# Performance work log

Measured on AMD Instinct MI355X. Metric: run time of the kernel, lower is better.

## Reference

```python
"""Hybrid YOCO-style decoder trunk: gated linear attention (GLA) self-decoder layer(s), then multi-head latent attention (MLA) cross-decoder layer(s) that all read ONE shared compressed K/V built from the residual stream after the last GLA layer.

Every layer: [half-step SwiGLU] -> [token mixer] -> [half-step SwiGLU] (Conformer macaron). Every sub-layer uses sandwich RMSNorm plus adaLN shift/scale/gate from a per-sequence conditioning vector c.
Inputs: x (BATCH, SEQ, D_MODEL) float32, c (BATCH, D_MODEL) float32, positions (BATCH, SEQ) int32, plus parameters.
Output: (BATCH, SEQ, D_MODEL).
"""
import jax, jax.numpy as jnp
from jax import lax

D_MODEL = 1024
BATCH = 8
SEQ = 4096
DEPTH = 2

N_A_LAYERS = DEPTH // 2
N_B_LAYERS = DEPTH - N_A_LAYERS
N_SUBLAYERS = 3
GLA_HEADS = 4
GLA_DK = D_MODEL // 2 // GLA_HEADS
GLA_DV = D_MODEL // GLA_HEADS
GLA_GATE_RANK = 16
GLA_TAU = 16.0
GLA_CHUNK = 64
MLA_HEADS = 8
QK_NOPE = 128
QK_ROPE = 64
V_HEAD = 128
KV_LORA = 256
Q_LORA = 384
ROPE_THETA = 10000.0
Q_BLOCK = 128
D_FF = 2816
EPS = 1e-6
MAX_POS_OFFSET = 1024


def rmsnorm(x, g):
    xf = x.astype(jnp.float32)
    y = xf * lax.rsqrt(jnp.mean(xf * xf, axis=-1, keepdims=True) + EPS)
    return (y * g.astype(jnp.float32)).astype(x.dtype)


def swiglu(h, w_gu, w_down):
    gate, up = jnp.split(h @ w_gu, 2, axis=-1)
    return (jax.nn.silu(gate) * up) @ w_down


def sublayer(x, shift, scale, gate, g_pre, g_post, fn, res_weight):
    h = rmsnorm(x, g_pre) * (1 + scale[:, None, :]) + shift[:, None, :]
    return x + res_weight * gate[:, None, :] * rmsnorm(fn(h), g_post)


def rope_tables(positions):
    inv_freq = ROPE_THETA ** (-jnp.arange(0, QK_ROPE, 2, dtype=jnp.float32) / QK_ROPE)
    ang = positions.astype(jnp.float32)[..., None] * inv_freq
    return jnp.cos(ang), jnp.sin(ang)


def apply_rope(x, cos, sin):
    cos = cos.astype(x.dtype)
    sin = sin.astype(x.dtype)
    x1, x2 = jnp.split(x, 2, axis=-1)
    return jnp.concatenate([x1 * cos - x2 * sin, x1 * sin + x2 * cos], axis=-1)


def gla_chunked(q, k, v, log_a):
    '''Causal gated linear attention, S_t = diag(a_t) S_{t-1} + k_t^T v_t, o_t = q_t S_t.
    q, k, log_a: (B, S, H, DK); v: (B, S, H, DV). Chunkwise: intra-chunk quadratic, inter-chunk state scan.'''
    B, S, H, DK = q.shape
    C = GLA_CHUNK
    N = S // C
    f32 = jnp.float32

    def chunks(t):
        return t.astype(f32).reshape(B, N, C, H, t.shape[-1]).transpose(0, 3, 1, 2, 4)

    q, k, v, log_a = chunks(q) * DK ** -0.5, chunks(k), chunks(v), chunks(log_a)
    b = jnp.cumsum(log_a, axis=3)
    b_last = b[:, :, :, -1:, :]
    q_dec = q * jnp.exp(b)
    k_dec = k * jnp.exp(-b)
    causal = jnp.tril(jnp.ones((C, C), dtype=bool))
    att = jnp.where(causal, jnp.einsum('bhnid,bhnjd->bhnij', q_dec, k_dec), 0.0)
    o_intra = jnp.einsum('bhnij,bhnjv->bhniv', att, v)
    upd = jnp.einsum('bhncd,bhncv->bhndv', k * jnp.exp(b_last - b), v)
    decay = jnp.exp(b_last[:, :, :, 0, :])

    def step(state, inp):
        dec, u = inp
        return dec[..., None] * state + u, state

    s0 = jnp.zeros((B, H, DK, v.shape[-1]), f32)
    _, states = lax.scan(step, s0, (jnp.moveaxis(decay, 2, 0), jnp.moveaxis(upd, 2, 0)))
    states = jnp.moveaxis(states, 0, 2)
    o = o_intra + jnp.einsum('bhncd,bhndv->bhncv', q_dec, states)
    return o.transpose(0, 2, 3, 1, 4).reshape(B, S, H, v.shape[-1])


def gla_mixer(h, w_in, w_gate_up, b_gate, g_out, w_out):
    B, S, _ = h.shape
    kd = GLA_HEADS * GLA_DK
    vd = GLA_HEADS * GLA_DV
    q, k, v, g_low, r = jnp.split(h @ w_in, [kd, 2 * kd, 2 * kd + vd, 2 * kd + vd + GLA_GATE_RANK], axis=-1)
    log_a = jax.nn.log_sigmoid((g_low @ w_gate_up + b_gate).astype(jnp.float32)) / GLA_TAU
    o = gla_chunked(q.reshape(B, S, GLA_HEADS, GLA_DK), k.reshape(B, S, GLA_HEADS, GLA_DK),
                    v.reshape(B, S, GLA_HEADS, GLA_DV), log_a.reshape(B, S, GLA_HEADS, GLA_DK))
    o = rmsnorm(o, g_out).astype(h.dtype).reshape(B, S, vd)
    return (o * jax.nn.silu(r)) @ w_out


def mla_shared_kv(h, w_kv_a, g_kv, w_kv_b, cos, sin):
    '''Shared key/value side of MLA: compressed latent, per-head keys/values, decoupled rotary key.'''
    B, S, _ = h.shape
    c_kv, k_pe = jnp.split(h @ w_kv_a, [KV_LORA], axis=-1)
    c_kv = rmsnorm(c_kv, g_kv)
    k_rope = apply_rope(k_pe, cos, sin)
    kv = (c_kv @ w_kv_b).reshape(B, S, MLA_HEADS, QK_NOPE + V_HEAD)
    k_nope, v = jnp.split(kv, [QK_NOPE], axis=-1)
    return k_nope, k_rope, v


def mla_mixer(h, k_nope, k_rope, v, w_dq, g_q, w_uq, w_out, cos, sin):
    B, S, _ = h.shape
    c_q = rmsnorm(h @ w_dq, g_q)
    q = (c_q @ w_uq).reshape(B, S, MLA_HEADS, QK_NOPE + QK_ROPE)
    q_nope, q_rope = jnp.split(q, [QK_NOPE], axis=-1)
    q_rope = apply_rope(q_rope, cos[:, :, None, :], sin[:, :, None, :])
    scale = (QK_NOPE + QK_ROPE) ** -0.5
    nb = S // Q_BLOCK
    qn_blocks = q_nope.reshape(B, nb, Q_BLOCK, MLA_HEADS, QK_NOPE).transpose(1, 0, 2, 3, 4)
    qr_blocks = q_rope.reshape(B, nb, Q_BLOCK, MLA_HEADS, QK_ROPE).transpose(1, 0, 2, 3, 4)
    key_pos = jnp.arange(S)
    neg = jnp.finfo(jnp.float32).min

    def attend(args):
        qn, qr, blk = args
        s = (jnp.einsum('bqhd,bkhd->bhqk', qn, k_nope) +
             jnp.einsum('bqhr,bkr->bhqk', qr, k_rope)).astype(jnp.float32) * scale
        q_pos = blk * Q_BLOCK + jnp.arange(Q_BLOCK)
        s = jnp.where(key_pos[None, :] <= q_pos[:, None], s, neg)
        p = jax.nn.softmax(s, axis=-1).astype(v.dtype)
        return jnp.einsum('bhqk,bkhv->bqhv', p, v)

    o = lax.map(attend, (qn_blocks, qr_blocks, jnp.arange(nb)))
    o = o.transpose(1, 0, 2, 3, 4).reshape(B, S, MLA_HEADS * V_HEAD)
    return o @ w_out


def setup_inputs(seed: int = 0) -> dict:
    key = jax.random.key(seed)
    ks = jax.random.split(key, 24)
    D = D_MODEL
    f32 = jnp.float32

    def w(k, shape, fan_in):
        return jax.random.normal(k, shape, f32) * fan_in ** -0.5

    def gain(k, shape):
        return 1.0 + 0.1 * jax.random.normal(k, shape, f32)

    def bias(k, shape):
        return 0.01 * jax.random.normal(k, shape, f32)

    gla_in_cols = 2 * GLA_HEADS * GLA_DK + 2 * GLA_HEADS * GLA_DV + GLA_GATE_RANK
    offsets = jax.random.randint(ks[2], (BATCH, 1), 0, MAX_POS_OFFSET, dtype=jnp.int32)
    return {
        'x': jax.random.normal(ks[0], (BATCH, SEQ, D), f32),
        'c': jax.random.normal(ks[1], (BATCH, D), f32),
        'positions': offsets + jnp.arange(SEQ, dtype=jnp.int32)[None, :],
        'cond_w': w(ks[3], (DEPTH, D, 3 * N_SUBLAYERS * D), D),
        'cond_b': bias(ks[4], (DEPTH, 3 * N_SUBLAYERS * D)),
        'norm_g': gain(ks[5], (DEPTH, N_SUBLAYERS, 2, D)),
        'ffn_w_gu': w(ks[6], (DEPTH, 2, D, 2 * D_FF), D),
        'ffn_w_down': w(ks[7], (DEPTH, 2, D_FF, D), D_FF),
        'gla_w_in': w(ks[8], (N_A_LAYERS, D, gla_in_cols), D),
        'gla_w_gate_up': w(ks[9], (N_A_LAYERS, GLA_GATE_RANK, GLA_HEADS * GLA_DK), GLA_GATE_RANK),
        'gla_b_gate': 0.1 * jax.random.normal(ks[10], (N_A_LAYERS, GLA_HEADS * GLA_DK), f32),
        'gla_g_out': gain(ks[11], (N_A_LAYERS, GLA_DV)),
        'gla_w_out': w(ks[12], (N_A_LAYERS, GLA_HEADS * GLA_DV, D), GLA_HEADS * GLA_DV),
        'kv_g_in': gain(ks[13], (D,)),
        'kv_cond_w': w(ks[14], (D, 2 * D), D),
        'kv_cond_b': bias(ks[15], (2 * D,)),
        'mla_w_kv_a': w(ks[16], (D, KV_LORA + QK_ROPE), D),
        'mla_g_kv': gain(ks[17], (KV_LORA,)),
        'mla_w_kv_b': w(ks[18], (KV_LORA, MLA_HEADS * (QK_NOPE + V_HEAD)), KV_LORA),
        'mla_w_dq': w(ks[19], (N_B_LAYERS, D, Q_LORA), D),
        'mla_g_q': gain(ks[20], (N_B_LAYERS, Q_LORA)),
        'mla_w_uq': w(ks[21], (N_B_LAYERS, Q_LORA, MLA_HEADS * (QK_NOPE + QK_ROPE)), Q_LORA),
        'mla_w_out': w(ks[22], (N_B_LAYERS, MLA_HEADS * V_HEAD, D), MLA_HEADS * V_HEAD),
    }


def reference(x, c, positions, cond_w, cond_b, norm_g, ffn_w_gu, ffn_w_down,
              gla_w_in, gla_w_gate_up, gla_b_gate, gla_g_out, gla_w_out,
              kv_g_in, kv_cond_w, kv_cond_b, mla_w_kv_a, mla_g_kv, mla_w_kv_b,
              mla_w_dq, mla_g_q, mla_w_uq, mla_w_out):
    cos, sin = rope_tables(positions)
    c_act = jax.nn.silu(c)
    k_nope = k_rope = v_shared = None
    for layer in range(DEPTH):
        mods = jnp.split(c_act @ cond_w[layer] + cond_b[layer], 3 * N_SUBLAYERS, axis=-1)
        g = norm_g[layer]
        x = sublayer(x, mods[0], mods[1], mods[2], g[0, 0], g[0, 1],
                     lambda h: swiglu(h, ffn_w_gu[layer, 0], ffn_w_down[layer, 0]), 0.5)
        if layer < N_A_LAYERS:
            i = layer
            x = sublayer(x, mods[3], mods[4], mods[5], g[1, 0], g[1, 1],
                         lambda h: gla_mixer(h, gla_w_in[i], gla_w_gate_up[i], gla_b_gate[i],
                                             gla_g_out[i], gla_w_out[i]), 1.0)
        else:
            i = layer - N_A_LAYERS
            x = sublayer(x, mods[3], mods[4], mods[5], g[1, 0], g[1, 1],
                         lambda h: mla_mixer(h, k_nope, k_rope, v_shared, mla_w_dq[i], mla_g_q[i],
                                             mla_w_uq[i], mla_w_out[i], cos, sin), 1.0)
        x = sublayer(x, mods[6], mods[7], mods[8], g[2, 0], g[2, 1],
                     lambda h: swiglu(h, ffn_w_gu[layer, 1], ffn_w_down[layer, 1]), 0.5)
        if layer == N_A_LAYERS - 1:
            kv_shift, kv_scale = jnp.split(c_act @ kv_cond_w + kv_cond_b, 2, axis=-1)
            h_kv = rmsnorm(x, kv_g_in) * (1 + kv_scale[:, None, :]) + kv_shift[:, None, :]
            k_nope, k_rope, v_shared = mla_shared_kv(h_kv, mla_w_kv_a, mla_g_kv, mla_w_kv_b, cos, sin)
    return x
```

## Files before the change

kernel.hip:

```cpp
#include <hip/hip_runtime.h>
#include <hip/hip_cooperative_groups.h>
#include <cstdio>
namespace cg = cooperative_groups;

#define LAS __attribute__((address_space(3)))
#define DI __device__ __forceinline__
typedef unsigned short bf16_t;
typedef short bf16x8 __attribute__((ext_vector_type(8)));
typedef float f32x2 __attribute__((ext_vector_type(2)));
typedef float f32x4 __attribute__((ext_vector_type(4)));
typedef float f32x16 __attribute__((ext_vector_type(16)));
typedef unsigned u32x2 __attribute__((ext_vector_type(2)));
typedef unsigned u32x4 __attribute__((ext_vector_type(4)));
typedef __bf16 bf16v2 __attribute__((ext_vector_type(2)));

#ifndef MULTI_LAUNCH
#define MULTI_LAUNCH 0
#endif
#ifndef DUP_MASK
#define DUP_MASK 0u
#endif

constexpr int T = 32768, D = 1024, SEQ = 4096, NB = 8, DFF = 2816;
constexpr int NTHREADS = 512;
constexpr int LDS_BYTES = 131072 + 16;
constexpr float EPS = 1e-6f;
constexpr int NPH = 27;

constexpr size_t SZ_WGU = (size_t)5632 * 1024 * 2, SZ_WDN = (size_t)1024 * 2816 * 2, SZ_WGIN = (size_t)3328 * 1024 * 2;
constexpr size_t OFF_WGU = 0;
constexpr size_t OFF_WDN = OFF_WGU + SZ_WGU;
constexpr size_t OFF_WGIN = OFF_WDN + SZ_WDN;
constexpr size_t OFF_WGOUT = OFF_WGIN + SZ_WGIN;
constexpr size_t OFF_WKVA = OFF_WGOUT + (size_t)1024 * 1024 * 2;
constexpr size_t OFF_WKVB = OFF_WKVA + (size_t)512 * 1024 * 2;
constexpr size_t OFF_WDQ = OFF_WKVB + (size_t)2048 * 256 * 2;
constexpr size_t OFF_WUQ = OFF_WDQ + (size_t)512 * 1024 * 2;
constexpr size_t OFF_WMOUT = OFF_WUQ + (size_t)1536 * 384 * 2;
constexpr size_t OFF_MODS = OFF_WMOUT + (size_t)1024 * 1024 * 2;
constexpr size_t OFF_KVMODS = OFF_MODS + (size_t)2 * 8 * 9216 * 4;
constexpr size_t OFF_COS = OFF_KVMODS + (size_t)8 * 2048 * 4;
constexpr size_t OFF_SIN = OFF_COS + (size_t)T * 32 * 4;
constexpr size_t OFF_GLOW = OFF_SIN + (size_t)T * 32 * 4;
constexpr size_t OFF_CKVN = OFF_GLOW + (size_t)T * 16 * 4;
constexpr size_t OFF_KROPE = OFF_CKVN + (size_t)T * 256 * 2;
constexpr size_t OFF_H = OFF_KROPE + (size_t)T * 64 * 2;
constexpr size_t OFF_Y = OFF_H + (size_t)T * 1024 * 2;
constexpr size_t OFF_BIG = OFF_Y + (size_t)T * 1024 * 4;
constexpr size_t SZ_BIG = (size_t)T * 2048 * 2 + (size_t)T * 1536 * 2;
constexpr size_t OFF_BAR = OFF_BIG + SZ_BIG;
constexpr size_t WS_END = OFF_BAR + 16384;
static_assert(WS_END <= (size_t)536870912, "workspace");
static_assert(SZ_BIG >= (size_t)T * 3328 * 2 && SZ_BIG >= (size_t)T * 2816 * 2, "big");

struct Prm {
    const float* x; const float* c; const int* pos; const float* cond_w; const float* cond_b; const float* norm_g;
    const float* ffn_gu; const float* ffn_dn; const float* gla_w_in; const float* gla_w_gate_up; const float* gla_b_gate;
    const float* gla_g_out; const float* gla_w_out; const float* kv_g_in; const float* kv_cond_w; const float* kv_cond_b;
    const float* w_kv_a; const float* g_kv; const float* w_kv_b; const float* w_dq; const float* g_q; const float* w_uq; const float* w_mout;
    float* out; unsigned char* ws; int ph_lo, ph_hi;
};

DI float bf2f(unsigned short b) { return __uint_as_float(((unsigned)b) << 16); }
DI unsigned pk2(float lo, float hi) { f32x2 v = {lo, hi}; bf16v2 b = __builtin_convertvector(v, bf16v2); return __builtin_bit_cast(unsigned, b); }
DI bf16_t f2bf(float f) { return (bf16_t)(pk2(f, 0.f) & 0xffffu); }
DI float lo_f(unsigned u) { return __uint_as_float(u << 16); }
DI float hi_f(unsigned u) { return __uint_as_float(u & 0xffff0000u); }
DI float wave_sum(float v) {
#pragma unroll
    for (int o = 32; o > 0; o >>= 1) v += __shfl_xor(v, o);
    return v;
}
DI float silu_f(float v) { return v / (1.f + __expf(-v)); }
DI int crow(int reg, int hf) { return (reg & 3) + 8 * (reg >> 2) + 4 * hf; }
DI int lthread() { int t = threadIdx.x; asm volatile("" : "+v"(t)); return t; }
DI int lblock() { int t = blockIdx.x; asm volatile("" : "+s"(t)); return t; }
#define MFMA32(a, b, c) __builtin_amdgcn_mfma_f32_32x32x16_bf16((a), (b), (c), 0, 0, 0)

namespace pg8 {
constexpr int BM = 256, BK = 64, HALF = 128, HTB = HALF * BK * 2, STAGE_BYTES = 8 * HTB, NXCD = 8, WGM = 8;
DI int lds_byte(int r, int c) { const int st = (r >> 4) * 2 + (c >> 5), rr = r & 15, cc = c & 31, ob = rr * 64 + cc * 2; return st * 1024 + (ob ^ (((ob >> 9) & 1) << 5)); }
DI void stage_rc(int b, int& R, int& C) { const int st = b / 1024, sb = b % 1024, swz = sb ^ (((sb >> 9) & 1) << 5); R = (st >> 1) * 16 + swz / 64; C = (st & 1) * 32 + (swz % 64) / 2; }
DI int perm32(int rho) { const int n = rho >> 4, i = rho & 15; return 8 * (i >> 2) + 4 * n + (i & 3); }

struct Unit { int pm, pn; };
struct Gemm { const bf16_t* A; const bf16_t* Bt; int M, N, K; };

struct StaticOrder {
    int nM, nN, nwg, G, c;
    DI void init(int M, int N, int G_, int c_) { nM = M / BM; nN = N / BM; nwg = nM * nN; G = G_; c = c_; }
    DI bool next(int i, Unit& u) const {
        const long L = (long)i * G + c; if (L >= nwg) return false;
        int wgid = (int)L; { const int q = nwg / NXCD, r = nwg % NXCD, xcd = wgid % NXCD, off = wgid / NXCD; wgid = (xcd < r ? xcd * (q + 1) : r * (q + 1) + (xcd - r) * q) + off; }
        const int nig = WGM * nN, gid = wgid / nig, fm = gid * WGM, gsz = (nM - fm) < WGM ? (nM - fm) : WGM;
        u.pm = fm + ((wgid % nig) % gsz); u.pn = (wgid % nig) / gsz; return true;
    }
};

struct EpiF32 {
    static constexpr bool PERM = false;
    float* C; int ldc;
    DI void operator()(const f32x4 (&acc)[2][2][4][2], const Unit& u, int wr, int wc, int fr, int fq) const {
        const int row0 = u.pm * BM + wr * 64 + fr, col0 = u.pn * BM + wc * 32 + 4 * fq;
#pragma unroll
        for (int ai = 0; ai < 2; ++ai)
#pragma unroll
            for (int m = 0; m < 4; ++m) { float* rowp = C + (size_t)(row0 + ai * HALF + m * 16) * ldc + col0;
#pragma unroll
                for (int bj = 0; bj < 2; ++bj)
#pragma unroll
                    for (int n = 0; n < 2; ++n) *(f32x4*)(rowp + bj * HALF + n * 16) = acc[ai][bj][m][n]; }
    }
};
struct EpiBf16 {
    static constexpr bool PERM = true;
    bf16_t* O; int ldc; float* glow; int glow_pn;
    DI void operator()(const f32x4 (&acc)[2][2][4][2], const Unit& u, int wr, int wc, int fr, int fq) const {
        const int row0 = u.pm * BM + wr * 64 + fr, col0 = u.pn * BM + wc * 32 + 8 * fq;
        const bool gl = (glow != nullptr) && (u.pn == glow_pn) && (wc == 0) && (fq < 2);
#pragma unroll
        for (int ai = 0; ai < 2; ++ai)
#pragma unroll
            for (int m = 0; m < 4; ++m) { const int row = row0 + ai * HALF + m * 16; bf16_t* rowp = O + (size_t)row * ldc + col0;
#pragma unroll
                for (int bj = 0; bj < 2; ++bj) { const f32x4 v0 = acc[ai][bj][m][0], v1 = acc[ai][bj][m][1];
                    u32x4 pk; pk[0] = pk2(v0[0], v0[1]); pk[1] = pk2(v0[2], v0[3]); pk[2] = pk2(v1[0], v1[1]); pk[3] = pk2(v1[2], v1[3]);
                    *(u32x4*)(rowp + bj * HALF) = pk;
                    if (bj == 0 && gl) { *(f32x4*)(glow + (size_t)row * 16 + 8 * fq) = v0; *(f32x4*)(glow + (size_t)row * 16 + 8 * fq + 4) = v1; } } }
    }
};
struct EpiSwiglu {
    static constexpr bool PERM = true;
    bf16_t* O;
    DI void operator()(const f32x4 (&acc)[2][2][4][2], const Unit& u, int wr, int wc, int fr, int fq) const {
        const int row0 = u.pm * BM + wr * 64 + fr, col0 = u.pn * HALF + wc * 32 + 8 * fq;
#pragma unroll
        for (int ai = 0; ai < 2; ++ai)
#pragma unroll
            for (int m = 0; m < 4; ++m) { bf16_t* rowp = O + (size_t)(row0 + ai * HALF + m * 16) * DFF + col0;
                const f32x4 g0 = acc[ai][0][m][0], g1 = acc[ai][0][m][1], u0 = acc[ai][1][m][0], u1 = acc[ai][1][m][1];
                u32x4 pk;
                pk[0] = pk2(silu_f(g0[0]) * u0[0], silu_f(g0[1]) * u0[1]); pk[1] = pk2(silu_f(g0[2]) * u0[2], silu_f(g0[3]) * u0[3]);
                pk[2] = pk2(silu_f(g1[0]) * u1[0], silu_f(g1[1]) * u1[1]); pk[3] = pk2(silu_f(g1[2]) * u1[2], silu_f(g1[3]) * u1[3]);
                *(u32x4*)rowp = pk; }
    }
};

template <class Epi>
DI void gemm_phase(LAS unsigned char* lds, const Gemm g, const StaticOrder& S, const Epi& E) {
    const int tid = lthread(), wid = __builtin_amdgcn_readfirstlane(tid >> 6), lane = tid & 63, wr = wid >> 2, wc = wid & 3, fr = lane & 15, fq = lane >> 4;
    const int K = g.K, nt = K / BK;
    unsigned voffA[2], voffB[2];
#pragma unroll
    for (int i = 0; i < 2; ++i) { int R, C; stage_rc(tid * 16 + i * 8192, R, C); const int Rb = Epi::PERM ? ((R & ~31) + perm32(R & 31)) : R;
        voffA[i] = (unsigned)(R * K + C) * 2u; voffB[i] = (unsigned)(Rb * K + C) * 2u; }
    const size_t kstep = (size_t)(BK * 2);
    const size_t hstep = (size_t)HALF * K * 2;
    const size_t tstep = 2 * hstep;
    const unsigned ldsw = (unsigned)wid * 1024u;
    const int aoff = lds_byte(wr * 64 + fr, fq * 8), boff = lds_byte(wc * 32 + fr, fq * 8);
#define PG8_SA(b, h) (((b) * 2 + (h)) * HTB)
#define PG8_SB(b, h) ((4 + (b) * 2 + (h)) * HTB)
#define PG8_STAGE(bufoff, gbase, voff) do { _Pragma("unroll") for (int _i = 0; _i < 2; ++_i) \
        __builtin_amdgcn_global_load_lds((const unsigned*)((const char*)(gbase) + (voff)[_i]), (LAS unsigned*)(lds + (bufoff) + ldsw + _i * 8192), 16, 0, 0); } while (0)
#define PG8_LDA(dst, b, h) do { _Pragma("unroll") for (int m = 0; m < 4; ++m) _Pragma("unroll") for (int k = 0; k < 2; ++k) dst[m][k] = *(const LAS bf16x8*)(lds + PG8_SA(b, h) + aoff + m * 2048 + k * 1024); } while (0)
#define PG8_LDB(dst, b, h) do { _Pragma("unroll") for (int n = 0; n < 2; ++n) _Pragma("unroll") for (int k = 0; k < 2; ++k) dst[n][k] = *(const LAS bf16x8*)(lds + PG8_SB(b, h) + boff + n * 2048 + k * 1024); } while (0)
#define PG8_MMA(ai, bj, At, Bt) do { __builtin_amdgcn_s_setprio(1); _Pragma("unroll") for (int m = 0; m < 4; ++m) _Pragma("unroll") for (int n = 0; n < 2; ++n) _Pragma("unroll") for (int k = 0; k < 2; ++k) \
        acc[ai][bj][m][n] = __builtin_amdgcn_mfma_f32_16x16x32_bf16(Bt[n][k], At[m][k], acc[ai][bj][m][n], 0, 0, 0); __builtin_amdgcn_s_setprio(0); } while (0)
#define PG8_WAIT_V(n) asm volatile("s_waitcnt vmcnt(" #n ")" ::: "memory")
#define PG8_WAIT_L(n) asm volatile("s_waitcnt lgkmcnt(" #n ")" ::: "memory")
#define PG8_BAR __builtin_amdgcn_s_barrier()
#define PG8_SCHED __builtin_amdgcn_sched_barrier(0)
    Unit cur, nxt; int ui = 0;
    if (!S.next(0, cur)) return;
    f32x4 acc[2][2][4][2];
#pragma unroll
    for (int a = 0; a < 2; ++a)
#pragma unroll
        for (int b = 0; b < 2; ++b)
#pragma unroll
            for (int m = 0; m < 4; ++m)
#pragma unroll
                for (int n = 0; n < 2; ++n) acc[a][b][m][n] = (f32x4){0.f, 0.f, 0.f, 0.f};
    bf16x8 At[4][2], B0[2][2], B1[2][2];
    const char* cA = (const char*)g.A + (size_t)cur.pm * tstep; const char* cB = (const char*)g.Bt + (size_t)cur.pn * tstep;
    PG8_STAGE(PG8_SB(0, 0), cB, voffB); PG8_STAGE(PG8_SA(0, 0), cA, voffA); PG8_STAGE(PG8_SB(0, 1), cB + hstep, voffB); PG8_STAGE(PG8_SA(0, 1), cA + hstep, voffA);
    if (wr == 1) PG8_BAR;
    PG8_WAIT_V(4); PG8_BAR;
    PG8_STAGE(PG8_SB(1, 0), cB + kstep, voffB); PG8_STAGE(PG8_SA(1, 0), cA + kstep, voffA); PG8_STAGE(PG8_SB(1, 1), cB + hstep + kstep, voffB);
    PG8_WAIT_V(6); PG8_BAR;
    for (;;) {
        const bool has_next = S.next(ui + 1, nxt);
        const char* nA = has_next ? (const char*)g.A + (size_t)nxt.pm * tstep : cA; const char* nB = has_next ? (const char*)g.Bt + (size_t)nxt.pn * tstep : cB;
        for (int t = 0; t < nt; t += 2) {
            const bool last = (t == nt - 2);
            const char* a1 = cA + (size_t)(t + 1) * kstep;
            const char* a2 = last ? nA : cA + (size_t)(t + 2) * kstep; const char* b2 = last ? nB : cB + (size_t)(t + 2) * kstep;
            const char* a3 = a2 + kstep; const char* b3 = b2 + kstep;
            PG8_LDB(B0, 0, 0); PG8_SCHED; PG8_LDA(At, 0, 0); PG8_STAGE(PG8_SA(1, 1), a1 + hstep, voffA);
            PG8_WAIT_L(8); PG8_BAR; PG8_WAIT_L(0); PG8_MMA(0, 0, At, B0); PG8_BAR; PG8_SCHED;
            PG8_LDB(B1, 0, 1); PG8_STAGE(PG8_SB(0, 0), b2, voffB);
            PG8_BAR; PG8_WAIT_L(0); PG8_MMA(0, 1, At, B1); PG8_BAR;
            PG8_LDA(At, 0, 1); PG8_STAGE(PG8_SA(0, 0), a2, voffA);
            PG8_BAR; PG8_WAIT_L(0); PG8_MMA(1, 0, At, B0); PG8_BAR; PG8_SCHED;
            PG8_STAGE(PG8_SB(0, 1), b2 + hstep, voffB);
            PG8_WAIT_V(6); PG8_BAR; PG8_MMA(1, 1, At, B1); PG8_BAR;
            PG8_LDB(B0, 1, 0); PG8_SCHED; PG8_LDA(At, 1, 0); PG8_STAGE(PG8_SA(0, 1), a2 + hstep, voffA);
            PG8_WAIT_L(8); PG8_BAR; PG8_WAIT_L(0); PG8_MMA(0, 0, At, B0); PG8_BAR; PG8_SCHED;
            PG8_LDB(B1, 1, 1); PG8_STAGE(PG8_SB(1, 0), b3, voffB);
            PG8_BAR; PG8_WAIT_L(0); PG8_MMA(0, 1, At, B1); PG8_BAR;
            PG8_LDA(At, 1, 1); PG8_STAGE(PG8_SA(1, 0), a3, voffA);
            PG8_BAR; PG8_WAIT_L(0); PG8_MMA(1, 0, At, B0); PG8_BAR; PG8_SCHED;
            PG8_STAGE(PG8_SB(1, 1), b3 + hstep, voffB);
            PG8_WAIT_V(6); PG8_BAR; PG8_MMA(1, 1, At, B1); PG8_BAR;
        }
        E(acc, cur, wr, wc, fr, fq);
        if (!has_next) break;
#pragma unroll
        for (int a = 0; a < 2; ++a)
#pragma unroll
            for (int b = 0; b < 2; ++b)
#pragma unroll
                for (int m = 0; m < 4; ++m)
#pragma unroll
                    for (int n = 0; n < 2; ++n) acc[a][b][m][n] = (f32x4){0.f, 0.f, 0.f, 0.f};
        cur = nxt; cA = nA; cB = nB; ++ui;
    }
    PG8_WAIT_V(0);
    if (wr == 0) PG8_BAR;
    PG8_BAR;
#undef PG8_SA
#undef PG8_SB
#undef PG8_STAGE
#undef PG8_LDA
#undef PG8_LDB
#undef PG8_MMA
#undef PG8_WAIT_V
#undef PG8_WAIT_L
#undef PG8_BAR
#undef PG8_SCHED
}
}

enum { WM_ID = 0, WM_GU, WM_GIN, WM_LIM320, WM_LIM384 };
DI int wmap(int mode, int r) {
    switch (mode) {
        case WM_GU: { const int t = r >> 8, w = r & 255; return w < 128 ? t * 128 + w : DFF + t * 128 + (w - 128); }
        case WM_GIN: return r < 2048 ? r : (r < 3072 ? r + 16 : (r < 3088 ? r - 1024 : -1));
        case WM_LIM320: return r < 320 ? r : -1;
        case WM_LIM384: return r < 384 ? r : -1;
        default: return r;
    }
}
DI void convert_w(LAS unsigned char* lds, const float* __restrict__ src, int K, int N, bf16_t* __restrict__ dst, int Nd, int mode) {
    LAS float* tile = (LAS float*)lds;
    const int tid = lthread(), ntk = K >> 6, ntiles = (Nd >> 6) * ntk;
    for (int t = lblock(); t < ntiles; t += gridDim.x) {
        const int r0 = (t / ntk) << 6, k0 = (t % ntk) << 6;
        { const int j = tid & 63, i0 = tid >> 6; const int n = wmap(mode, r0 + j);
#pragma unroll
          for (int ii = 0; ii < 8; ++ii) { const int i = i0 + ii * 8; tile[i * 65 + j] = (n >= 0) ? src[(size_t)(k0 + i) * N + n] : 0.f; } }
        __syncthreads();
        { const int i = tid & 63, j0 = tid >> 6;
#pragma unroll
          for (int jj = 0; jj < 8; ++jj) { const int j = j0 + jj * 8; dst[(size_t)(r0 + j) * K + k0 + i] = f2bf(tile[i * 65 + j]); } }
        __syncthreads();
    }
}
DI void convert_ffn(LAS unsigned char* lds, const Prm& p, int l, int f) {
    const int idx = l * 2 + f;
    convert_w(lds, p.ffn_gu + (size_t)idx * 1024 * 5632, 1024, 5632, (bf16_t*)(p.ws + OFF_WGU), 5632, WM_GU);
    convert_w(lds, p.ffn_dn + (size_t)idx * 2816 * 1024, 2816, 1024, (bf16_t*)(p.ws + OFF_WDN), 1024, WM_ID);
}

DI void mods_phase(LAS unsigned char* lds, const Prm& p) {
    LAS float* cact = (LAS float*)lds;
    LAS float* red = (LAS float*)(lds + 32768);
    const int tid = lthread();
    for (int i = tid; i < 8192; i += NTHREADS) cact[i] = silu_f(p.c[i]);
    __syncthreads();
    float* mods = (float*)(p.ws + OFF_MODS); float* kvm = (float*)(p.ws + OFF_KVMODS);
    for (int item = lblock(); item < 320; item += gridDim.x) {
        const int col0 = item * 64;
        const float* W; int N, cc; const float* bias; float* out; int obs;
        if (col0 < 18432) { const int l = col0 / 9216; cc = col0 - l * 9216; W = p.cond_w + (size_t)l * 1024 * 9216; N = 9216; bias = p.cond_b + l * 9216; out = mods + (size_t)l * 8 * 9216; obs = 9216; }
        else { cc = col0 - 18432; W = p.kv_cond_w; N = 2048; bias = p.kv_cond_b; out = kvm; obs = 2048; }
        const int j = tid & 63, kg = tid >> 6;
        float a0 = 0.f, a1 = 0.f, a2 = 0.f, a3 = 0.f, a4 = 0.f, a5 = 0.f, a6 = 0.f, a7 = 0.f;
        const float* wp = W + (size_t)(kg * 128) * N + cc + j;
#pragma unroll 4
        for (int k = 0; k < 128; ++k) { const float w = wp[(size_t)k * N]; const int kk = kg * 128 + k;
            a0 += cact[kk] * w; a1 += cact[1024 + kk] * w; a2 += cact[2048 + kk] * w; a3 += cact[3072 + kk] * w;
            a4 += cact[4096 + kk] * w; a5 += cact[5120 + kk] * w; a6 += cact[6144 + kk] * w; a7 += cact[7168 + kk] * w; }
        red[(kg * 8 + 0) * 64 + j] = a0; red[(kg * 8 + 1) * 64 + j] = a1; red[(kg * 8 + 2) * 64 + j] = a2; red[(kg * 8 + 3) * 64 + j] = a3;
        red[(kg * 8 + 4) * 64 + j] = a4; red[(kg * 8 + 5) * 64 + j] = a5; red[(kg * 8 + 6) * 64 + j] = a6; red[(kg * 8 + 7) * 64 + j] = a7;
        __syncthreads();
        { const int b = tid >> 6; float s = bias[cc + j];
#pragma unroll
          for (int q = 0; q < 8; ++q) s += red[(q * 8 + b) * 64 + j];
          out[(size_t)b * obs + cc + j] = s; }
        __syncthreads();
    }
}
DI void rope_tables(const Prm& p) {
    float* COS = (float*)(p.ws + OFF_COS); float* SIN = (float*)(p.ws + OFF_SIN);
    const int gt = lblock() * NTHREADS + lthread(), nth = gridDim.x * NTHREADS;
    for (int idx = gt; idx < T * 32; idx += nth) {
        const int t = idx >> 5, i = idx & 31;
        const float inv = powf(10000.f, -(float)(2 * i) / 64.f);
        const float ang = (float)p.pos[t] * inv;
        COS[idx] = cosf(ang); SIN[idx] = sinf(ang);
    }
}

struct RowP {
    const float* xin; const float* y; float* xout; float rw; const float* gate; int gate_bs; const float* g_post;
    const float* g1; const float* sh1; const float* sc1; int bs1; bf16_t* h1;
    const float* g2; const float* sh2; const float* sc2; int bs2; bf16_t* h2;
};
DI void rowwise_phase(const RowP& a) {
    const int tidx_ = lthread(); const int lane = tidx_ & 63, gw = lblock() * 8 + (tidx_ >> 6), nw = gridDim.x * 8;
    for (int row = gw; row < T; row += nw) {
        const int b = row >> 12;
        f32x4 xv[4];
#pragma unroll
        for (int i = 0; i < 4; ++i) xv[i] = *(const f32x4*)(a.xin + (size_t)row * D + i * 256 + lane * 4);
        if (a.y) {
            f32x4 yv[4]; float ss = 0.f;
#pragma unroll
            for (int i = 0; i < 4; ++i) { yv[i] = *(const f32x4*)(a.y + (size_t)row * D + i * 256 + lane * 4);
                ss += yv[i][0] * yv[i][0] + yv[i][1] * yv[i][1] + yv[i][2] * yv[i][2] + yv[i][3] * yv[i][3]; }
            ss = wave_sum(ss);
            const float rstd = rsqrtf(ss * (1.f / D) + EPS) * a.rw;
#pragma unroll
            for (int i = 0; i < 4; ++i) { const int col = i * 256 + lane * 4;
                const f32x4 gt = *(const f32x4*)(a.gate + (size_t)b * a.gate_bs + col), gp = *(const f32x4*)(a.g_post + col);
                xv[i] = xv[i] + gt * (yv[i] * rstd) * gp;
                *(f32x4*)(a.xout + (size_t)row * D + col) = xv[i]; }
        }
        if (a.h1) {
            float ss = 0.f;
#pragma unroll
            for (int i = 0; i < 4; ++i) ss += xv[i][0] * xv[i][0] + xv[i][1] * xv[i][1] + xv[i][2] * xv[i][2] + xv[i][3] * xv[i][3];
            ss = wave_sum(ss);
            const float rstd = rsqrtf(ss * (1.f / D) + EPS);
#pragma unroll
            for (int i = 0; i < 4; ++i) { const int col = i * 256 + lane * 4;
                const f32x4 g = *(const f32x4*)(a.g1 + col), sc = *(const f32x4*)(a.sc1 + (size_t)b * a.bs1 + col), sh = *(const f32x4*)(a.sh1 + (size_t)b * a.bs1 + col);
                const f32x4 hv = (xv[i] * rstd) * g * (sc + 1.f) + sh;
                u32x2 pk; pk[0] = pk2(hv[0], hv[1]); pk[1] = pk2(hv[2], hv[3]);
                *(u32x2*)(a.h1 + (size_t)row * D + col) = pk; }
            if (a.h2) {
#pragma unroll
                for (int i = 0; i < 4; ++i) { const int col = i * 256 + lane * 4;
                    const f32x4 g = *(const f32x4*)(a.g2 + col), sc = *(const f32x4*)(a.sc2 + (size_t)b * a.bs2 + col), sh = *(const f32x4*)(a.sh2 + (size_t)b * a.bs2 + col);
                    const f32x4 hv = (xv[i] * rstd) * g * (sc + 1.f) + sh;
                    u32x2 pk; pk[0] = pk2(hv[0], hv[1]); pk[1] = pk2(hv[2], hv[3]);
                    *(u32x2*)(a.h2 + (size_t)row * D + col) = pk; }
            }
        }
    }
}

DI void ckv_phase(const Prm& p) {
    const float* raw = (const float*)(p.ws + OFF_Y); bf16_t* ckvn = (bf16_t*)(p.ws + OFF_CKVN); bf16_t* krope = (bf16_t*)(p.ws + OFF_KROPE);
    const float* COS = (const float*)(p.ws + OFF_COS); const float* SIN = (const float*)(p.ws + OFF_SIN);
    const int tidx_ = lthread(); const int lane = tidx_ & 63, gw = lblock() * 8 + (tidx_ >> 6), nw = gridDim.x * 8;
    for (int row = gw; row < T; row += nw) {
        const f32x4 v = *(const f32x4*)(raw + (size_t)row * 512 + lane * 4);
        float ss = wave_sum(v[0] * v[0] + v[1] * v[1] + v[2] * v[2] + v[3] * v[3]);
        const float rstd = rsqrtf(ss * (1.f / 256.f) + EPS);
        const f32x4 g = *(const f32x4*)(p.g_kv + lane * 4);
        u32x2 pk; pk[0] = pk2(v[0] * rstd * g[0], v[1] * rstd * g[1]); pk[1] = pk2(v[2] * rstd * g[2], v[3] * rstd * g[3]);
        *(u32x2*)(ckvn + (size_t)row * 256 + lane * 4) = pk;
        if (lane < 32) {
            const float x1 = raw[(size_t)row * 512 + 256 + lane], x2 = raw[(size_t)row * 512 + 288 + lane];
            const float c = COS[(size_t)row * 32 + lane], s = SIN[(size_t)row * 32 + lane];
            krope[(size_t)row * 64 + lane] = f2bf(x1 * c - x2 * s);
            krope[(size_t)row * 64 + 32 + lane] = f2bf(x1 * s + x2 * c);
        }
    }
}
DI void cq_phase(const Prm& p) {
    const float* raw = (const float*)(p.ws + OFF_Y); bf16_t* cqn = (bf16_t*)(p.ws + OFF_Y + (size_t)T * 512 * 4);
    const int tidx_ = lthread(); const int lane = tidx_ & 63, gw = lblock() * 8 + (tidx_ >> 6), nw = gridDim.x * 8;
    for (int row = gw; row < T; row += nw) {
        f32x2 v[3]; float ss = 0.f;
#pragma unroll
        for (int i = 0; i < 3; ++i) { v[i] = *(const f32x2*)(raw + (size_t)row * 512 + i * 128 + lane * 2); ss += v[i][0] * v[i][0] + v[i][1] * v[i][1]; }
        ss = wave_sum(ss);
        const float rstd = rsqrtf(ss * (1.f / 384.f) + EPS);
#pragma unroll
        for (int i = 0; i < 3; ++i) { const f32x2 g = *(const f32x2*)(p.g_q + i * 128 + lane * 2);
            *(unsigned*)(cqn + (size_t)row * 384 + i * 128 + lane * 2) = pk2(v[i][0] * rstd * g[0], v[i][1] * rstd * g[1]); }
    }
}
DI void gla_gate_phase(const Prm& p) {
    const float* og = (const float*)(p.ws + OFF_Y); const bf16_t* proj = (const bf16_t*)(p.ws + OFF_BIG); bf16_t* hout = (bf16_t*)(p.ws + OFF_H);
    const int tidx_ = lthread(); const int lane = tidx_ & 63, gw = lblock() * 8 + (tidx_ >> 6), nw = gridDim.x * 8;
    for (int row = gw; row < T; row += nw) {
        f32x4 v[4]; float ss = 0.f;
#pragma unroll
        for (int i = 0; i < 4; ++i) { v[i] = *(const f32x4*)(og + (size_t)row * D + lane * 16 + i * 4); ss += v[i][0] * v[i][0] + v[i][1] * v[i][1] + v[i][2] * v[i][2] + v[i][3] * v[i][3]; }
#pragma unroll
        for (int o = 8; o > 0; o >>= 1) ss += __shfl_xor(ss, o);
        const float rstd = rsqrtf(ss * (1.f / 256.f) + EPS);
        const u32x4 r0 = *(const u32x4*)(proj + (size_t)row * 3328 + 2048 + lane * 16), r1 = *(const u32x4*)(proj + (size_t)row * 3328 + 2048 + lane * 16 + 8);
        const int gc = (lane & 15) * 16;
        u32x4 o0, o1;
#pragma unroll
        for (int i = 0; i < 4; ++i) {
            const f32x4 g = *(const f32x4*)(p.gla_g_out + gc + i * 4);
            const unsigned ra = (i < 2) ? r0[2 * i] : r1[2 * (i - 2)], rb = (i < 2) ? r0[2 * i + 1] : r1[2 * (i - 2) + 1];
            const float e0 = v[i][0] * rstd * g[0] * silu_f(lo_f(ra)), e1 = v[i][1] * rstd * g[1] * silu_f(hi_f(ra));
            const float e2 = v[i][2] * rstd * g[2] * silu_f(lo_f(rb)), e3 = v[i][3] * rstd * g[3] * silu_f(hi_f(rb));
            if (i < 2) { o0[2 * i] = pk2(e0, e1); o0[2 * i + 1] = pk2(e2, e3); } else { o1[2 * (i - 2)] = pk2(e0, e1); o1[2 * (i - 2) + 1] = pk2(e2, e3); }
        }
        *(u32x4*)(hout + (size_t)row * D + lane * 16) = o0; *(u32x4*)(hout + (size_t)row * D + lane * 16 + 8) = o1;
    }
}

DI void gla_phase(LAS unsigned char* lds, const Prm& p) {
    const int tid = lthread(), wid = __builtin_amdgcn_readfirstlane(tid >> 6), lane = tid & 63, r = lane & 31, hf = lane >> 5;
    LAS float* GL = (LAS float*)(lds);
    LAS float* LA = (LAS float*)(lds + 4096);
    LAS float* SEG = (LAS float*)(lds + 36864);
    LAS float* BL = (LAS float*)(lds + 38912);
    LAS unsigned char* QD = lds + 39424;
    LAS unsigned char* KD = lds + 56832;
    LAS unsigned char* KUT = lds + 74240;
    LAS unsigned char* VTs = lds + 92672;
    LAS unsigned char* ATT = lds + 97280;
    LAS unsigned char* ST = lds + 106496;
    const bf16_t* proj = (const bf16_t*)(p.ws + OFF_BIG); const float* glow = (const float*)(p.ws + OFF_GLOW); float* og = (float*)(p.ws + OFF_Y);
    const float qscale = 0.08838834764831845f;
    for (int item = lblock(); item < 256; item += gridDim.x) {
        const int b = item >> 5, h = (item >> 3) & 3, sl = item & 7;
        const int seg = tid >> 7, c = tid & 127;
        float wg[16];
#pragma unroll
        for (int q = 0; q < 16; ++q) wg[q] = p.gla_w_gate_up[q * 512 + h * 128 + c];
        const float bg = p.gla_b_gate[h * 128 + c];
        for (int i = tid; i < 32 * 136 / 2; i += NTHREADS) ((LAS unsigned*)ST)[i] = 0u;
        f32x16 Sacc;
#pragma unroll
        for (int q = 0; q < 16; ++q) Sacc[q] = 0.f;
        __syncthreads();
        const size_t tok0 = (size_t)b * SEQ;
        u32x4 qraw[2], kraw[2], vraw; f32x4 glraw;
        const int qrow0 = tid >> 4, qc8 = tid & 15;
        const int vrow = tid >> 2, vc8 = tid & 3;
#define GLA_LOAD(n_) do { const size_t t0_ = tok0 + (size_t)(n_) * 64; \
        _Pragma("unroll") for (int it = 0; it < 2; ++it) { const bf16_t* rp = proj + (t0_ + qrow0 + 32 * it) * 3328 + h * 128 + qc8 * 8; qraw[it] = *(const u32x4*)rp; kraw[it] = *(const u32x4*)(rp + 512); } \
        if (tid < 256) { vraw = *(const u32x4*)(proj + (t0_ + vrow) * 3328 + 1024 + h * 256 + sl * 32 + vc8 * 8); glraw = *(const f32x4*)(glow + (t0_ + vrow) * 16 + vc8 * 4); } } while (0)
        GLA_LOAD(0);
        for (int n = 0; n < 64; ++n) {
            const size_t t0 = tok0 + (size_t)n * 64;
            if (tid < 256) *(LAS f32x4*)(GL + vrow * 16 + vc8 * 4) = glraw;
            __syncthreads();
            float bs[16]; float run = 0.f;
#pragma unroll
            for (int i = 0; i < 16; ++i) { const int row = seg * 16 + i; float z = bg;
                const f32x4 g0 = *(const LAS f32x4*)(GL + row * 16), g1 = *(const LAS f32x4*)(GL + row * 16 + 4), g2 = *(const LAS f32x4*)(GL + row * 16 + 8), g3 = *(const LAS f32x4*)(GL + row * 16 + 12);
                z += g0[0] * wg[0] + g0[1] * wg[1] + g0[2] * wg[2] + g0[3] * wg[3] + g1[0] * wg[4] + g1[1] * wg[5] + g1[2] * wg[6] + g1[3] * wg[7]
                   + g2[0] * wg[8] + g2[1] * wg[9] + g2[2] * wg[10] + g2[3] * wg[11] + g3[0] * wg[12] + g3[1] * wg[13] + g3[2] * wg[14] + g3[3] * wg[15];
                const float ls = fminf(z, 0.f) - log1pf(expf(-fabsf(z)));
                run += ls * 0.0625f; bs[i] = run; }
            SEG[seg * 128 + c] = run;
            __syncthreads();
            { float off = 0.f;
#pragma unroll
              for (int s = 0; s < 3; ++s) off += (s < seg) ? SEG[s * 128 + c] : 0.f;
#pragma unroll
              for (int i = 0; i < 16; ++i) LA[(seg * 16 + i) * 128 + c] = bs[i] + off;
              if (seg == 3) BL[c] = bs[15] + off; }
            __syncthreads();
#pragma unroll
            for (int it = 0; it < 2; ++it) { const int row = qrow0 + 32 * it;
                const f32x4 b0 = *(const LAS f32x4*)(LA + row * 128 + qc8 * 8), b1 = *(const LAS f32x4*)(LA + row * 128 + qc8 * 8 + 4);
                const f32x4 l0 = *(const LAS f32x4*)(BL + qc8 * 8), l1 = *(const LAS f32x4*)(BL + qc8 * 8 + 4);
                u32x4 qd, kd;
#pragma unroll
                for (int j2 = 0; j2 < 4; ++j2) {
                    const float ba = (j2 < 2) ? b0[2 * j2] : b1[2 * (j2 - 2)], bb = (j2 < 2) ? b0[2 * j2 + 1] : b1[2 * (j2 - 2) + 1];
                    const float la_ = (j2 < 2) ? l0[2 * j2] : l1[2 * (j2 - 2)], lb_ = (j2 < 2) ? l0[2 * j2 + 1] : l1[2 * (j2 - 2) + 1];
                    const float qa = lo_f(qraw[it][j2]), qb = hi_f(qraw[it][j2]), ka = lo_f(kraw[it][j2]), kb = hi_f(kraw[it][j2]);
                    qd[j2] = pk2(qa * qscale * __expf(ba), qb * qscale * __expf(bb));
                    kd[j2] = pk2(ka * __expf(-ba), kb * __expf(-bb));
                    *(LAS bf16_t*)(KUT + ((qc8 * 8 + 2 * j2) * 72 + row) * 2) = f2bf(ka * __expf(la_ - ba));
                    *(LAS bf16_t*)(KUT + ((qc8 * 8 + 2 * j2 + 1) * 72 + row) * 2) = f2bf(kb * __expf(lb_ - bb));
                }
                *(LAS u32x4*)(QD + (row * 136 + qc8 * 8) * 2) = qd; *(LAS u32x4*)(KD + (row * 136 + qc8 * 8) * 2) = kd; }
            if (tid < 256) {
#pragma unroll
                for (int j2 = 0; j2 < 4; ++j2) {
                    *(LAS bf16_t*)(VTs + ((vc8 * 8 + 2 * j2) * 72 + vrow) * 2) = (bf16_t)(vraw[j2] & 0xffffu);
                    *(LAS bf16_t*)(VTs + ((vc8 * 8 + 2 * j2 + 1) * 72 + vrow) * 2) = (bf16_t)(vraw[j2] >> 16); }
            }
            if (n < 63) GLA_LOAD(n + 1);
            __syncthreads();
            if (wid < 4) {
                const int ti = wid >> 1, tj = wid & 1;
                f32x16 acc;
#pragma unroll
                for (int q = 0; q < 16; ++q) acc[q] = 0.f;
                if (tj <= ti) {
#pragma unroll
                    for (int ks = 0; ks < 8; ++ks) {
                        const bf16x8 a = *(const LAS bf16x8*)(QD + ((32 * ti + r) * 136 + ks * 16 + 8 * hf) * 2);
                        const bf16x8 bb = *(const LAS bf16x8*)(KD + ((32 * tj + r) * 136 + ks * 16 + 8 * hf) * 2);
                        acc = MFMA32(a, bb, acc); }
                }
#pragma unroll
                for (int q = 0; q < 16; ++q) { const int i = 32 * ti + crow(q, hf), j = 32 * tj + r;
                    const float v = (j <= i) ? acc[q] : 0.f;
                    *(LAS bf16_t*)(ATT + (i * 72 + j) * 2) = f2bf(v); }
            } else {
                const int dt = wid - 4;
#pragma unroll
                for (int q = 0; q < 16; ++q) Sacc[q] *= __expf(BL[32 * dt + crow(q, hf)]);
#pragma unroll
                for (int ks = 0; ks < 4; ++ks) {
                    const bf16x8 a = *(const LAS bf16x8*)(KUT + ((32 * dt + r) * 72 + ks * 16 + 8 * hf) * 2);
                    const bf16x8 bb = *(const LAS bf16x8*)(VTs + (r * 72 + ks * 16 + 8 * hf) * 2);
                    Sacc = MFMA32(a, bb, Sacc); }
            }
            __syncthreads();
            if (wid < 2) {
                const int ti = wid;
                f32x16 acc;
#pragma unroll
                for (int q = 0; q < 16; ++q) acc[q] = 0.f;
#pragma unroll
                for (int ks = 0; ks < 4; ++ks) {
                    const bf16x8 a = *(const LAS bf16x8*)(ATT + ((32 * ti + r) * 72 + ks * 16 + 8 * hf) * 2);
                    const bf16x8 bb = *(const LAS bf16x8*)(VTs + (r * 72 + ks * 16 + 8 * hf) * 2);
                    acc = MFMA32(a, bb, acc); }
#pragma unroll
                for (int ks = 0; ks < 8; ++ks) {
                    const bf16x8 a = *(const LAS bf16x8*)(QD + ((32 * ti + r) * 136 + ks * 16 + 8 * hf) * 2);
                    const bf16x8 bb = *(const LAS bf16x8*)(ST + (r * 136 + ks * 16 + 8 * hf) * 2);
                    acc = MFMA32(a, bb, acc); }
#pragma unroll
                for (int q = 0; q < 16; ++q) og[(t0 + 32 * ti + crow(q, hf)) * D + h * 256 + sl * 32 + r] = acc[q];
            }
            __syncthreads();
            if (wid >= 4) {
                const int dt = wid - 4;
#pragma unroll
                for (int g = 0; g < 4; ++g) { u32x2 pk; pk[0] = pk2(Sacc[4 * g], Sacc[4 * g + 1]); pk[1] = pk2(Sacc[4 * g + 2], Sacc[4 * g + 3]);
                    *(LAS u32x2*)(ST + (r * 136 + 32 * dt + 8 * g + 4 * hf) * 2) = pk; }
            }
        }
#undef GLA_LOAD
        __syncthreads();
    }
}

DI void attn_phase(LAS unsigned char* lds, const Prm& p) {
    const int tid = lthread(), wid = __builtin_amdgcn_readfirstlane(tid >> 6), lane = tid & 63, r = lane & 31, hf = lane >> 5;
    constexpr int KT_STRIDE = 400, KT_BYTES = 64 * KT_STRIDE, VT_STRIDE = 144, VT_BYTES = 128 * VT_STRIDE;
    LAS unsigned char* KT = lds;
    LAS unsigned char* VT = lds + 2 * KT_BYTES;
    const bf16_t* Q = (const bf16_t*)(p.ws + OFF_BIG + (size_t)T * 2048 * 2); const bf16_t* KV = (const bf16_t*)(p.ws + OFF_BIG);
    const bf16_t* KR = (const bf16_t*)(p.ws + OFF_KROPE); bf16_t* AO = (bf16_t*)(p.ws + OFF_H);
    const float* COS = (const float*)(p.ws + OFF_COS); const float* SIN = (const float*)(p.ws + OFF_SIN);
    const float SC = 0.07216878364870322f * 1.4426950408889634f;
    for (int it = lblock(); it < 1024; it += gridDim.x) {
        const int pass = it >> 8, blk = it & 255, bh = blk & 63, g = blk >> 6;
        const int qt = (pass == 0) ? g : (pass == 1) ? 7 - g : (pass == 2) ? 8 + g : 15 - g;
        const int b = bh >> 3, h = bh & 7, q0 = qt * 256;
        const size_t tok0 = (size_t)b * SEQ;
        const int qpos = q0 + 32 * wid + r;
        const size_t qrow = tok0 + qpos;
        bf16x8 qf[12];
        { const bf16_t* qp = Q + qrow * 1536 + h * 192 + 8 * hf;
#pragma unroll
          for (int ks = 0; ks < 12; ++ks) qf[ks] = *(const bf16x8*)(qp + ks * 16);
#pragma unroll
          for (int pr = 0; pr < 2; ++pr) {
              const int i0 = 16 * pr + 8 * hf;
              const f32x4 c0 = *(const f32x4*)(COS + qrow * 32 + i0), c1 = *(const f32x4*)(COS + qrow * 32 + i0 + 4);
              const f32x4 s0 = *(const f32x4*)(SIN + qrow * 32 + i0), s1 = *(const f32x4*)(SIN + qrow * 32 + i0 + 4);
              bf16x8 x1v = qf[8 + pr], x2v = qf[10 + pr], o1, o2;
#pragma unroll
              for (int j = 0; j < 8; ++j) { const float cc = (j < 4) ? c0[j & 3] : c1[j & 3], ss = (j < 4) ? s0[j & 3] : s1[j & 3];
                  const float x1 = bf2f((unsigned short)x1v[j]), x2 = bf2f((unsigned short)x2v[j]);
                  o1[j] = (short)f2bf(x1 * cc - x2 * ss); o2[j] = (short)f2bf(x1 * ss + x2 * cc); }
              qf[8 + pr] = o1; qf[10 + pr] = o2; } }
        float m = -1e30f, l = 0.f;
        f32x16 O[4];
#pragma unroll
        for (int d = 0; d < 4; ++d)
#pragma unroll
            for (int q = 0; q < 16; ++q) O[d][q] = 0.f;
        const int nkt = 4 * (qt + 1);
        u32x4 kraw[3], vraw[2];
        const int kkey = tid >> 4, kc8 = tid & 15;
        const int rkey = tid >> 3, rc8 = tid & 7;
        const int vp = tid >> 4, vc8 = tid & 15;
        const int vrd0 = r * VT_STRIDE + 8 * ((hf) ^ (r >> 3)), vrd1 = r * VT_STRIDE + 8 * ((2 + hf) ^ (r >> 3));
const unsigned offk0 = (unsigned)(kkey * 2048 + kc8 * 8), offk1 = offk0 + 32u * 2048u, offr = (unsigned)(rkey * 64 + rc8 * 8);
        const unsigned offv0 = (unsigned)(2 * vp * 2048 + 128 + vc8 * 8), offv1 = offv0 + 2048u;
        const bf16_t* kvb0 = KV + tok0 * 2048 + h * 256; const bf16_t* krb0 = KR + tok0 * 64;
#define ATT_LOAD(kt_) do { const bf16_t* kvb_ = kvb0 + (size_t)(kt_) * 64 * 2048; const bf16_t* krb_ = krb0 + (size_t)(kt_) * 64 * 64; \
        kraw[0] = *(const u32x4*)(kvb_ + offk0); kraw[1] = *(const u32x4*)(kvb_ + offk1); \
        kraw[2] = *(const u32x4*)(krb_ + offr); \
        vraw[0] = *(const u32x4*)(kvb_ + offv0); vraw[1] = *(const u32x4*)(kvb_ + offv1); } while (0)
#define ATT_STORE(buf_) do { LAS unsigned char* kt_ = KT + (buf_) * KT_BYTES; LAS unsigned char* vt_ = VT + (buf_) * VT_BYTES; \
        *(LAS u32x4*)(kt_ + kkey * KT_STRIDE + kc8 * 16) = kraw[0]; *(LAS u32x4*)(kt_ + (kkey + 32) * KT_STRIDE + kc8 * 16) = kraw[1]; \
        *(LAS u32x4*)(kt_ + rkey * KT_STRIDE + 256 + rc8 * 16) = kraw[2]; \
        _Pragma("unroll") for (int j2 = 0; j2 < 4; ++j2) { \
            const unsigned lo_ = (vraw[0][j2] & 0xffffu) | (vraw[1][j2] << 16), hi_ = (vraw[0][j2] >> 16) | (vraw[1][j2] & 0xffff0000u); \
            *(LAS unsigned*)(vt_ + (vc8 * 8 + 2 * j2) * VT_STRIDE + 4 * (vp ^ (2 * vc8))) = lo_; \
            *(LAS unsigned*)(vt_ + (vc8 * 8 + 2 * j2 + 1) * VT_STRIDE + 4 * (vp ^ (2 * vc8))) = hi_; } } while (0)
        ATT_LOAD(0); ATT_STORE(0);
        __syncthreads();
        for (int kt = 0; kt < nkt; ++kt) {
            const int cur = kt & 1;
            const bool more = (kt + 1 < nkt);
            if (more) ATT_LOAD(kt + 1);
            const int kbase = kt * 64;
            if (kbase <= q0 + 32 * wid + 31) {
                const LAS unsigned char* ktb = KT + cur * KT_BYTES; const LAS unsigned char* vtb = VT + cur * VT_BYTES;
                f32x16 s0, s1;
#pragma unroll
                for (int q = 0; q < 16; ++q) { s0[q] = 0.f; s1[q] = 0.f; }
#pragma unroll
                for (int ks = 0; ks < 12; ++ks) {
                    const bf16x8 a0 = *(const LAS bf16x8*)(ktb + r * KT_STRIDE + ks * 32 + 16 * hf);
                    const bf16x8 a1 = *(const LAS bf16x8*)(ktb + (32 + r) * KT_STRIDE + ks * 32 + 16 * hf);
                    s0 = MFMA32(a0, qf[ks], s0); s1 = MFMA32(a1, qf[ks], s1);
                    }
                const bool diag = (kbase + 63 > q0 + 32 * wid);
                float mx = -1e30f;
#pragma unroll
                for (int q = 0; q < 16; ++q) {
                    float v0 = s0[q] * SC, v1 = s1[q] * SC;
                    if (diag) { const int key = kbase + crow(q, hf); if (key > qpos) v0 = -1e30f; if (key + 32 > qpos) v1 = -1e30f; }
                    s0[q] = v0; s1[q] = v1; mx = fmaxf(mx, fmaxf(v0, v1)); }
                mx = fmaxf(mx, __shfl_xor(mx, 32));
                const float mn = fmaxf(m, mx), alpha = __builtin_amdgcn_exp2f(m - mn);
                m = mn;
                float ls = 0.f;
#pragma unroll
                for (int q = 0; q < 16; ++q) { s0[q] = __builtin_amdgcn_exp2f(s0[q] - mn); s1[q] = __builtin_amdgcn_exp2f(s1[q] - mn); ls += s0[q] + s1[q]; }
                l = l * alpha + ls;
#pragma unroll
                for (int d = 0; d < 4; ++d)
#pragma unroll
                    for (int q = 0; q < 16; ++q) O[d][q] *= alpha;
                bf16x8 pb[2][2];
#pragma unroll
                for (int s = 0; s < 2; ++s) {
                    u32x4 t0, t1;
#pragma unroll
                    for (int j2 = 0; j2 < 4; ++j2) { t0[j2] = pk2(s0[8 * s + 2 * j2], s0[8 * s + 2 * j2 + 1]); t1[j2] = pk2(s1[8 * s + 2 * j2], s1[8 * s + 2 * j2 + 1]); }
                    pb[0][s] = __builtin_bit_cast(bf16x8, t0); pb[1][s] = __builtin_bit_cast(bf16x8, t1); }
#pragma unroll
                for (int d = 0; d < 4; ++d) {
#pragma unroll
                    for (int ksub = 0; ksub < 2; ++ksub)
#pragma unroll
                        for (int s = 0; s < 2; ++s) {
                            const int imm = d * 32 * VT_STRIDE + 32 * (((2 * ksub + s) ^ d) & 3);
                            const u32x2 lo = *(const LAS u32x2*)(vtb + vrd0 + imm);
                            const u32x2 hi = *(const LAS u32x2*)(vtb + vrd1 + imm);
                            u32x4 av; av[0] = lo[0]; av[1] = lo[1]; av[2] = hi[0]; av[3] = hi[1];
                            O[d] = MFMA32(__builtin_bit_cast(bf16x8, av), pb[ksub][s], O[d]); }
                }
            }
            if (more) ATT_STORE(cur ^ 1);
            __syncthreads();
        }
#undef ATT_LOAD
#undef ATT_STORE
        l += __shfl_xor(l, 32);
        const float inv = 1.f / l;
#pragma unroll
        for (int d = 0; d < 4; ++d)
#pragma unroll
            for (int g4 = 0; g4 < 4; ++g4) { u32x2 pk; pk[0] = pk2(O[d][4 * g4] * inv, O[d][4 * g4 + 1] * inv); pk[1] = pk2(O[d][4 * g4 + 2] * inv, O[d][4 * g4 + 3] * inv);
                *(u32x2*)(AO + qrow * D + h * 128 + 32 * d + 8 * g4 + 4 * hf) = pk; }
    }
}


#define XB_TMO      128
#define XB_XCNT(j)  (256  + 64 * (j))
#define XB_XSUB(j)  (1280 + 64 * (j))
#define XB_XGEN(j)  (2304 + 64 * (j))
#define XB_TOP      3328
#define XB_TOPGEN   3392
#define XCD_BAR_WORDS 3456
#define XB_SPIN_CAP (1u << 22)
DI unsigned xb_ld(unsigned* p)              { return __hip_atomic_load(p, __ATOMIC_RELAXED, __HIP_MEMORY_SCOPE_AGENT); }
DI unsigned xb_add(unsigned* p, unsigned v) { return __hip_atomic_fetch_add(p, v, __ATOMIC_RELAXED, __HIP_MEMORY_SCOPE_AGENT); }
DI unsigned xb_xcc_id() { return (unsigned)__builtin_amdgcn_s_getreg((3 << 11) | 20) & 0xFu; }
#define XB_SPIN(cond, bar) do { unsigned _sp = 0; while (cond) { __builtin_amdgcn_s_sleep(1); \
    if ((++_sp & 255u) == 0u) { if (xb_ld(&(bar)[XB_TMO])) break; if (_sp > XB_SPIN_CAP) { atomicAdd(&(bar)[XB_TMO], 1u); break; } } } } while (0)
struct XcdBarrier { unsigned* bar; unsigned x; volatile LAS unsigned* st; };
DI XcdBarrier xcd_barrier_post(unsigned* bar, volatile LAS unsigned* st) {
    XcdBarrier b; b.bar = bar; b.x = xb_xcc_id(); b.st = st;
    if (threadIdx.x == 0) (void)xb_add(&bar[XB_XCNT(b.x)], 1u);
    return b;
}
DI void xcd_barrier_complete(unsigned* bar, unsigned x, unsigned& nloc, unsigned& nx) {
    const unsigned G = gridDim.x * gridDim.y * gridDim.z;
    unsigned sum, cnt, mine, sp = 0u;
    for (;;) {
        sum = 0u; cnt = 0u; mine = 0u;
#pragma unroll
        for (unsigned j = 0; j < 16; ++j) { const unsigned c = xb_ld(&bar[XB_XCNT(j)]); sum += c; cnt += (c > 0u) ? 1u : 0u; mine = (j == x) ? c : mine; }
        if (sum == G) break;
        __builtin_amdgcn_s_sleep(1);
        if ((++sp & 255u) == 0u) { if (xb_ld(&bar[XB_TMO])) break; if (sp > XB_SPIN_CAP) { atomicAdd(&bar[XB_TMO], 1u); break; } }
    }
    nloc = mine > 0u ? mine : 1u; nx = cnt > 0u ? cnt : 1u;
}
DI void xcd_barrier(const XcdBarrier& b) {
    asm volatile("s_waitcnt vmcnt(0)" ::: "memory");
    __syncthreads();
    if (threadIdx.x == 0) {
        unsigned* bar = b.bar;
        __builtin_amdgcn_s_waitcnt(0);
        unsigned nloc = b.st[0], nx = b.st[1];
        if (nloc == 0u) { xcd_barrier_complete(bar, b.x, nloc, nx); b.st[0] = nloc; b.st[1] = nx; }
        const unsigned old = xb_add(&bar[XB_XSUB(b.x)], 1u);
        const unsigned gen = old / nloc;
        if (old + 1u == (gen + 1u) * nloc) {
            __builtin_amdgcn_fence(__ATOMIC_RELEASE, "agent");
            asm volatile("s_waitcnt vmcnt(0)" ::: "memory");
            const unsigned og = xb_add(&bar[XB_TOP], 1u);
            const unsigned tg = og / nx;
            if (og + 1u == (tg + 1u) * nx) xb_add(&bar[XB_TOPGEN], 1u);
            else XB_SPIN(xb_ld(&bar[XB_TOPGEN]) == tg, bar);
            __builtin_amdgcn_fence(__ATOMIC_ACQUIRE, "agent");
            xb_add(&bar[XB_XGEN(b.x)], 1u);
            asm volatile("s_waitcnt vmcnt(0)" ::: "memory");
        } else {
            XB_SPIN(xb_ld(&bar[XB_XGEN(b.x)]) == gen, bar);
            __builtin_amdgcn_fence(__ATOMIC_ACQUIRE, "agent");
            asm volatile("s_waitcnt vmcnt(0)" ::: "memory");
        }
    }
    __syncthreads();
}

__global__ void __launch_bounds__(NTHREADS) fwd_megakernel(Prm p) {
    extern __shared__ __attribute__((aligned(16))) unsigned char lds_raw[];
    LAS unsigned char* lds = (LAS unsigned char*)lds_raw;
    cg::grid_group grid = cg::this_grid();
    if (threadIdx.x < 4) ((LAS unsigned*)(lds + 131072))[threadIdx.x] = 0u;
    __syncthreads();
    XcdBarrier xbar = xcd_barrier_post((unsigned*)(p.ws + OFF_BAR), (volatile LAS unsigned*)(lds + 131072));
    unsigned char* ws = p.ws;
    float* mods = (float*)(ws + OFF_MODS); float* kvm = (float*)(ws + OFF_KVMODS);
    bf16_t* H = (bf16_t*)(ws + OFF_H); float* Y = (float*)(ws + OFF_Y); bf16_t* BIG = (bf16_t*)(ws + OFF_BIG);
    const int G = gridDim.x, cblk = lblock();
#pragma unroll 1
    for (int ph = p.ph_lo; ph < p.ph_hi; ++ph) {
#if DUP_MASK
      const int nrep = ((DUP_MASK >> ph) & 1u) ? 2 : 1;
#pragma unroll 1
      for (int rep = 0; rep < nrep; ++rep)
#endif
        switch (ph) {
        case 0: {
            mods_phase(lds, p);
            rope_tables(p);
            convert_w(lds, p.gla_w_in, 1024, 3088, (bf16_t*)(ws + OFF_WGIN), 3328, WM_GIN);
            convert_w(lds, p.gla_w_out, 1024, 1024, (bf16_t*)(ws + OFF_WGOUT), 1024, WM_ID);
            convert_w(lds, p.w_kv_a, 1024, 320, (bf16_t*)(ws + OFF_WKVA), 512, WM_LIM320);
            convert_w(lds, p.w_kv_b, 256, 2048, (bf16_t*)(ws + OFF_WKVB), 2048, WM_ID);
            convert_w(lds, p.w_dq, 1024, 384, (bf16_t*)(ws + OFF_WDQ), 512, WM_LIM384);
            convert_w(lds, p.w_uq, 384, 1536, (bf16_t*)(ws + OFF_WUQ), 1536, WM_ID);
            convert_w(lds, p.w_mout, 1024, 1024, (bf16_t*)(ws + OFF_WMOUT), 1024, WM_ID);
            convert_ffn(lds, p, 0, 0);
        } break;
        case 1: case 4: case 9: case 12: case 17: case 23: case 26: {
            const int ps = (ph == 1) ? -1 : (ph == 4) ? 0 : (ph == 9) ? 1 : (ph == 12) ? 2 : (ph == 17) ? 3 : (ph == 23) ? 4 : 5;
            RowP a;
            a.xin = (ph <= 4) ? p.x : p.out; a.y = nullptr; a.xout = p.out; a.rw = 0.f; a.gate = nullptr; a.gate_bs = 9216; a.g_post = nullptr;
            a.g1 = nullptr; a.sh1 = nullptr; a.sc1 = nullptr; a.bs1 = 9216; a.h1 = nullptr; a.g2 = nullptr; a.sh2 = nullptr; a.sc2 = nullptr; a.bs2 = 2048; a.h2 = nullptr;
            if (ps >= 0) { const int l = ps / 3, s = ps % 3; a.y = Y; a.rw = (s == 1) ? 1.f : 0.5f;
                a.gate = mods + (size_t)l * 8 * 9216 + (3 * s + 2) * 1024; a.g_post = p.norm_g + ((l * 3 + s) * 2 + 1) * 1024; }
            const int pre = ps + 1;
            if (pre < 6) { const int l = pre / 3, s = pre % 3; a.h1 = H; a.g1 = p.norm_g + ((l * 3 + s) * 2) * 1024;
                a.sh1 = mods + (size_t)l * 8 * 9216 + (3 * s) * 1024; a.sc1 = mods + (size_t)l * 8 * 9216 + (3 * s + 1) * 1024; }
            if (ph == 12) { a.h2 = BIG; a.g2 = p.kv_g_in; a.sh2 = kvm; a.sc2 = kvm + 1024; }
            rowwise_phase(a);
            if (ph == 4) convert_ffn(lds, p, 0, 1);
            if (ph == 12) convert_ffn(lds, p, 1, 0);
            if (ph == 17) convert_ffn(lds, p, 1, 1);
        } break;
        case 2: case 10: case 15: case 24: {
            pg8::Gemm g{H, (const bf16_t*)(ws + OFF_WGU), T, 5632, 1024}; pg8::StaticOrder S; S.init(T, 5632, G, cblk);
            pg8::EpiSwiglu E{BIG};
            pg8::gemm_phase<pg8::EpiSwiglu>(lds, g, S, E);
        } break;
        case 3: case 11: case 16: case 25: case 8: case 22: case 13: {
            pg8::Gemm g; pg8::EpiF32 E;
            if (ph == 8) { g = pg8::Gemm{H, (const bf16_t*)(ws + OFF_WGOUT), T, 1024, 1024}; E = pg8::EpiF32{Y, 1024}; }
            else if (ph == 22) { g = pg8::Gemm{H, (const bf16_t*)(ws + OFF_WMOUT), T, 1024, 1024}; E = pg8::EpiF32{Y, 1024}; }
            else if (ph == 13) { g = pg8::Gemm{BIG, (const bf16_t*)(ws + OFF_WKVA), T, 512, 1024}; E = pg8::EpiF32{Y, 512}; }
            else { g = pg8::Gemm{BIG, (const bf16_t*)(ws + OFF_WDN), T, 1024, 2816}; E = pg8::EpiF32{Y, 1024}; }
            pg8::StaticOrder S; S.init(T, g.N, G, cblk);
            pg8::gemm_phase<pg8::EpiF32>(lds, g, S, E);
        } break;
        case 5: case 20: {
            pg8::Gemm g; pg8::EpiBf16 E;
            if (ph == 5) { g = pg8::Gemm{H, (const bf16_t*)(ws + OFF_WGIN), T, 3328, 1024}; E = pg8::EpiBf16{BIG, 3328, (float*)(ws + OFF_GLOW), 12}; }
            else { g = pg8::Gemm{(const bf16_t*)(ws + OFF_Y + (size_t)T * 512 * 4), (const bf16_t*)(ws + OFF_WUQ), T, 1536, 384}; E = pg8::EpiBf16{(bf16_t*)(ws + OFF_BIG + (size_t)T * 2048 * 2), 1536, nullptr, -1}; }
            pg8::StaticOrder S; S.init(T, g.N, G, cblk);
            pg8::gemm_phase<pg8::EpiBf16>(lds, g, S, E);
        } break;
        case 6: gla_phase(lds, p); break;
        case 7: gla_gate_phase(p); break;
        case 14: ckv_phase(p); break;
        case 18: {
            { pg8::Gemm g{H, (const bf16_t*)(ws + OFF_WDQ), T, 512, 1024}; pg8::EpiF32 E{Y, 512}; pg8::StaticOrder S; S.init(T, 512, G, cblk);
              pg8::gemm_phase<pg8::EpiF32>(lds, g, S, E); }
            { pg8::Gemm g{(const bf16_t*)(ws + OFF_CKVN), (const bf16_t*)(ws + OFF_WKVB), T, 2048, 256}; pg8::EpiBf16 E{BIG, 2048, nullptr, -1}; pg8::StaticOrder S; S.init(T, 2048, G, cblk);
              pg8::gemm_phase<pg8::EpiBf16>(lds, g, S, E); }
        } break;
        case 19: cq_phase(p); break;
        case 21: attn_phase(lds, p); break;
        default: break;
        }
        if (ph + 1 < p.ph_hi) { if (p.ph_hi > NPH) grid.sync(); else xcd_barrier(xbar); }
    }
}

extern "C" void kernel_launch(void* const* d_in, const int* in_sizes, int n_in, void* d_out, int out_size, void* d_ws, size_t ws_size, hipStream_t stream) {
    static int grid_blocks = 0;
    if (grid_blocks == 0) {
        if (n_in != 23 || ws_size < WS_END) { fprintf(stderr, "kernel_launch: unexpected n_in %d / ws %zu (need %zu)\n", n_in, ws_size, (size_t)WS_END); grid_blocks = -1; return; }
        int dev = 0, cus = 0, per_cu = 0;
        (void)hipGetDevice(&dev);
        (void)hipDeviceGetAttribute(&cus, hipDeviceAttributeMultiprocessorCount, dev);
        if (hipFuncSetAttribute((const void*)fwd_megakernel, hipFuncAttributeMaxDynamicSharedMemorySize, LDS_BYTES) != hipSuccess) { fprintf(stderr, "kernel_launch: hipFuncSetAttribute failed\n"); grid_blocks = -1; return; }
        if (hipOccupancyMaxActiveBlocksPerMultiprocessor(&per_cu, (const void*)fwd_megakernel, NTHREADS, LDS_BYTES) != hipSuccess || per_cu < 1) { fprintf(stderr, "kernel_launch: occupancy query says %d\n", per_cu); per_cu = 1; }
        (void)hipGetLastError();
        grid_blocks = cus * 1;
        fprintf(stderr, "kernel_launch: cus %d per_cu %d grid %d\n", cus, per_cu, grid_blocks);
    }
    if (grid_blocks < 0) return;
    Prm p{};
    p.x = (const float*)d_in[0]; p.c = (const float*)d_in[1]; p.pos = (const int*)d_in[2]; p.cond_w = (const float*)d_in[3]; p.cond_b = (const float*)d_in[4];
    p.norm_g = (const float*)d_in[5]; p.ffn_gu = (const float*)d_in[6]; p.ffn_dn = (const float*)d_in[7]; p.gla_w_in = (const float*)d_in[8];
    p.gla_w_gate_up = (const float*)d_in[9]; p.gla_b_gate = (const float*)d_in[10]; p.gla_g_out = (const float*)d_in[11]; p.gla_w_out = (const float*)d_in[12];
    p.kv_g_in = (const float*)d_in[13]; p.kv_cond_w = (const float*)d_in[14]; p.kv_cond_b = (const float*)d_in[15]; p.w_kv_a = (const float*)d_in[16];
    p.g_kv = (const float*)d_in[17]; p.w_kv_b = (const float*)d_in[18]; p.w_dq = (const float*)d_in[19]; p.g_q = (const float*)d_in[20];
    p.w_uq = (const float*)d_in[21]; p.w_mout = (const float*)d_in[22];
    p.out = (float*)d_out; p.ws = (unsigned char*)d_ws;
    (void)hipMemsetAsync((unsigned char*)d_ws + OFF_BAR, 0, 16384, stream);
#if MULTI_LAUNCH
    for (int ph = 0; ph < NPH; ++ph) {
        p.ph_lo = ph; p.ph_hi = ph + 1;
        hipLaunchKernelGGL(fwd_megakernel, dim3(grid_blocks), dim3(NTHREADS), LDS_BYTES, stream, p);
    }
#else
    p.ph_lo = 0; p.ph_hi = NPH;
    void* args[] = {&p};
    hipError_t e = hipLaunchCooperativeKernel((const void*)fwd_megakernel, dim3(grid_blocks), dim3(NTHREADS), args, LDS_BYTES, stream);
    if (e != hipSuccess) fprintf(stderr, "cooperative launch failed: %s (grid %d)\n", hipGetErrorString(e), grid_blocks);
#endif
}
```

Measured before the change: 5.123 ms.

## Split GLA into parallel per-chunk phase and separate inter-chunk state scan

The single sequential GLA phase, where each of 256 work items walked all 64 chunks serially, is replaced by two phases. The first processes all 2048 (batch, head, chunk) items in parallel: it computes the gate cumsum, the intra-chunk attention output, and the decayed Q, K-transpose, V-transpose and per-chunk decay, and writes them to workspace. The second scans the state across chunks and adds the inter-chunk contribution into a separate buffer, which the gate phase then sums with the intra-chunk output. This exposes far more parallelism across the grid, at the cost of an extra grid barrier and extra global traffic for the intermediates; it also swizzles the LDS layout and relocates the barrier area in the workspace.

```diff
diff --git a/kernel.hip b/kernel.hip
--- a/kernel.hip
+++ b/kernel.hip
@@ -25,10 +25,12 @@
 constexpr int NTHREADS = 512;
 constexpr int LDS_BYTES = 131072 + 16;
 constexpr float EPS = 1e-6f;
-constexpr int NPH = 27;
+enum { PH_PRO = 0, PH_ROW0, PH_A_G1, PH_A_G2, PH_ROW1, PH_GIN, PH_GLA_CHUNK, PH_GLA_SCAN, PH_GLA_GATE, PH_GOUT, PH_ROW2, PH_B_G1, PH_B_G2, PH_ROW3,
+       PH_KVA, PH_CKV, PH_C_G1, PH_C_G2, PH_ROW4, PH_DQ_KVB, PH_CQ, PH_UQ, PH_ATTN, PH_MOUT, PH_ROW5, PH_D_G1, PH_D_G2, PH_ROW6, NPH };
 
 constexpr size_t SZ_WGU = (size_t)5632 * 1024 * 2, SZ_WDN = (size_t)1024 * 2816 * 2, SZ_WGIN = (size_t)3328 * 1024 * 2;
-constexpr size_t OFF_WGU = 0;
+constexpr size_t OFF_BAR = 0;
+constexpr size_t OFF_WGU = 16384;
 constexpr size_t OFF_WDN = OFF_WGU + SZ_WGU;
 constexpr size_t OFF_WGIN = OFF_WDN + SZ_WDN;
 constexpr size_t OFF_WGOUT = OFF_WGIN + SZ_WGIN;
@@ -48,8 +50,9 @@
 constexpr size_t OFF_Y = OFF_H + (size_t)T * 1024 * 2;
 constexpr size_t OFF_BIG = OFF_Y + (size_t)T * 1024 * 4;
 constexpr size_t SZ_BIG = (size_t)T * 2048 * 2 + (size_t)T * 1536 * 2;
-constexpr size_t OFF_BAR = OFF_BIG + SZ_BIG;
-constexpr size_t WS_END = OFF_BAR + 16384;
+constexpr size_t OFF_VTA = OFF_BIG + (size_t)T * 3328 * 2;
+constexpr size_t OFF_DEC = OFF_VTA + (size_t)1536 * 32768;
+constexpr size_t WS_END = (OFF_DEC + (size_t)2048 * 512 > OFF_BIG + SZ_BIG) ? OFF_DEC + (size_t)2048 * 512 : OFF_BIG + SZ_BIG;
 static_assert(WS_END <= (size_t)536870912, "workspace");
 static_assert(SZ_BIG >= (size_t)T * 3328 * 2 && SZ_BIG >= (size_t)T * 2816 * 2, "big");
 
@@ -397,11 +400,13 @@
 }
 DI void gla_gate_phase(const Prm& p) {
     const float* og = (const float*)(p.ws + OFF_Y); const bf16_t* proj = (const bf16_t*)(p.ws + OFF_BIG); bf16_t* hout = (bf16_t*)(p.ws + OFF_H);
+    const float* oint = (const float*)(p.ws + OFF_BIG);
     const int tidx_ = lthread(); const int lane = tidx_ & 63, gw = lblock() * 8 + (tidx_ >> 6), nw = gridDim.x * 8;
     for (int row = gw; row < T; row += nw) {
         f32x4 v[4]; float ss = 0.f;
 #pragma unroll
-        for (int i = 0; i < 4; ++i) { v[i] = *(const f32x4*)(og + (size_t)row * D + lane * 16 + i * 4); ss += v[i][0] * v[i][0] + v[i][1] * v[i][1] + v[i][2] * v[i][2] + v[i][3] * v[i][3]; }
+        for (int i = 0; i < 4; ++i) { v[i] = *(const f32x4*)(og + (size_t)row * D + lane * 16 + i * 4) + *(const f32x4*)(oint + (size_t)row * 1664 + lane * 16 + i * 4);
+            ss += v[i][0] * v[i][0] + v[i][1] * v[i][1] + v[i][2] * v[i][2] + v[i][3] * v[i][3]; }
 #pragma unroll
         for (int o = 8; o > 0; o >>= 1) ss += __shfl_xor(ss, o);
         const float rstd = rsqrtf(ss * (1.f / 256.f) + EPS);
@@ -420,140 +425,210 @@
     }
 }
 
-DI void gla_phase(LAS unsigned char* lds, const Prm& p) {
+DI bf16_t* gla_vt_ptr(unsigned char* ws, int ci) { return (bf16_t*)(ci < 1536 ? ws + OFF_VTA + (size_t)ci * 32768 : ws + OFF_CKVN + (size_t)(ci - 1536) * 32768); }
+DI void gla_chunk_phase(LAS unsigned char* lds, const Prm& p) {
     const int tid = lthread(), wid = __builtin_amdgcn_readfirstlane(tid >> 6), lane = tid & 63, r = lane & 31, hf = lane >> 5;
     LAS float* GL = (LAS float*)(lds);
     LAS float* LA = (LAS float*)(lds + 4096);
+    LAS unsigned char* ATT = lds + 4096;
     LAS float* SEG = (LAS float*)(lds + 36864);
     LAS float* BL = (LAS float*)(lds + 38912);
     LAS unsigned char* QD = lds + 39424;
     LAS unsigned char* KD = lds + 56832;
     LAS unsigned char* KUT = lds + 74240;
     LAS unsigned char* VTs = lds + 92672;
-    LAS unsigned char* ATT = lds + 97280;
-    LAS unsigned char* ST = lds + 106496;
     const bf16_t* proj = (const bf16_t*)(p.ws + OFF_BIG); const float* glow = (const float*)(p.ws + OFF_GLOW); float* og = (float*)(p.ws + OFF_Y);
+    bf16_t* QDg = (bf16_t*)(p.ws + OFF_H); bf16_t* KUTg = (bf16_t*)(p.ws + OFF_H + (size_t)2048 * 16384); float* DECg = (float*)(p.ws + OFF_DEC);
     const float qscale = 0.08838834764831845f;
-    for (int item = lblock(); item < 256; item += gridDim.x) {
-        const int b = item >> 5, h = (item >> 3) & 3, sl = item & 7;
-        const int seg = tid >> 7, c = tid & 127;
+    const int seg = tid >> 7, c = tid & 127;
+    const int kp = tid >> 4, kc8 = tid & 15;
+    const int vpp = tid >> 5, vc8 = tid & 31;
+    const int grow = tid >> 2, gc4 = tid & 3;
+    for (int ci = lblock(); ci < 2048; ci += gridDim.x) {
+        const int b = ci >> 8, h = (ci >> 6) & 3, n = ci & 63;
+        const size_t t0 = (size_t)b * SEQ + (size_t)n * 64;
         float wg[16];
 #pragma unroll
         for (int q = 0; q < 16; ++q) wg[q] = p.gla_w_gate_up[q * 512 + h * 128 + c];
         const float bg = p.gla_b_gate[h * 128 + c];
-        for (int i = tid; i < 32 * 136 / 2; i += NTHREADS) ((LAS unsigned*)ST)[i] = 0u;
-        f32x16 Sacc;
-#pragma unroll
-        for (int q = 0; q < 16; ++q) Sacc[q] = 0.f;
-        __syncthreads();
-        const size_t tok0 = (size_t)b * SEQ;
-        u32x4 qraw[2], kraw[2], vraw; f32x4 glraw;
-        const int qrow0 = tid >> 4, qc8 = tid & 15;
-        const int vrow = tid >> 2, vc8 = tid & 3;
-#define GLA_LOAD(n_) do { const size_t t0_ = tok0 + (size_t)(n_) * 64; \
-        _Pragma("unroll") for (int it = 0; it < 2; ++it) { const bf16_t* rp = proj + (t0_ + qrow0 + 32 * it) * 3328 + h * 128 + qc8 * 8; qraw[it] = *(const u32x4*)rp; kraw[it] = *(const u32x4*)(rp + 512); } \
-        if (tid < 256) { vraw = *(const u32x4*)(proj + (t0_ + vrow) * 3328 + 1024 + h * 256 + sl * 32 + vc8 * 8); glraw = *(const f32x4*)(glow + (t0_ + vrow) * 16 + vc8 * 4); } } while (0)
-        GLA_LOAD(0);
-        for (int n = 0; n < 64; ++n) {
-            const size_t t0 = tok0 + (size_t)n * 64;
-            if (tid < 256) *(LAS f32x4*)(GL + vrow * 16 + vc8 * 4) = glraw;
-            __syncthreads();
-            float bs[16]; float run = 0.f;
-#pragma unroll
-            for (int i = 0; i < 16; ++i) { const int row = seg * 16 + i; float z = bg;
-                const f32x4 g0 = *(const LAS f32x4*)(GL + row * 16), g1 = *(const LAS f32x4*)(GL + row * 16 + 4), g2 = *(const LAS f32x4*)(GL + row * 16 + 8), g3 = *(const LAS f32x4*)(GL + row * 16 + 12);
-                z += g0[0] * wg[0] + g0[1] * wg[1] + g0[2] * wg[2] + g0[3] * wg[3] + g1[0] * wg[4] + g1[1] * wg[5] + g1[2] * wg[6] + g1[3] * wg[7]
-                   + g2[0] * wg[8] + g2[1] * wg[9] + g2[2] * wg[10] + g2[3] * wg[11] + g3[0] * wg[12] + g3[1] * wg[13] + g3[2] * wg[14] + g3[3] * wg[15];
-                const float ls = fminf(z, 0.f) - log1pf(expf(-fabsf(z)));
-                run += ls * 0.0625f; bs[i] = run; }
-            SEG[seg * 128 + c] = run;
-            __syncthreads();
-            { float off = 0.f;
-#pragma unroll
-              for (int s = 0; s < 3; ++s) off += (s < seg) ? SEG[s * 128 + c] : 0.f;
-#pragma unroll
-              for (int i = 0; i < 16; ++i) LA[(seg * 16 + i) * 128 + c] = bs[i] + off;
-              if (seg == 3) BL[c] = bs[15] + off; }
-            __syncthreads();
-#pragma unroll
-            for (int it = 0; it < 2; ++it) { const int row = qrow0 + 32 * it;
-                const f32x4 b0 = *(const LAS f32x4*)(LA + row * 128 + qc8 * 8), b1 = *(const LAS f32x4*)(LA + row * 128 + qc8 * 8 + 4);
-                const f32x4 l0 = *(const LAS f32x4*)(BL + qc8 * 8), l1 = *(const LAS f32x4*)(BL + qc8 * 8 + 4);
-                u32x4 qd, kd;
-#pragma unroll
-                for (int j2 = 0; j2 < 4; ++j2) {
-                    const float ba = (j2 < 2) ? b0[2 * j2] : b1[2 * (j2 - 2)], bb = (j2 < 2) ? b0[2 * j2 + 1] : b1[2 * (j2 - 2) + 1];
-                    const float la_ = (j2 < 2) ? l0[2 * j2] : l1[2 * (j2 - 2)], lb_ = (j2 < 2) ? l0[2 * j2 + 1] : l1[2 * (j2 - 2) + 1];
-                    const float qa = lo_f(qraw[it][j2]), qb = hi_f(qraw[it][j2]), ka = lo_f(kraw[it][j2]), kb = hi_f(kraw[it][j2]);
-                    qd[j2] = pk2(qa * qscale * __expf(ba), qb * qscale * __expf(bb));
-                    kd[j2] = pk2(ka * __expf(-ba), kb * __expf(-bb));
-                    *(LAS bf16_t*)(KUT + ((qc8 * 8 + 2 * j2) * 72 + row) * 2) = f2bf(ka * __expf(la_ - ba));
-                    *(LAS bf16_t*)(KUT + ((qc8 * 8 + 2 * j2 + 1) * 72 + row) * 2) = f2bf(kb * __expf(lb_ - bb));
-                }
-                *(LAS u32x4*)(QD + (row * 136 + qc8 * 8) * 2) = qd; *(LAS u32x4*)(KD + (row * 136 + qc8 * 8) * 2) = kd; }
-            if (tid < 256) {
-#pragma unroll
-                for (int j2 = 0; j2 < 4; ++j2) {
-                    *(LAS bf16_t*)(VTs + ((vc8 * 8 + 2 * j2) * 72 + vrow) * 2) = (bf16_t)(vraw[j2] & 0xffffu);
-                    *(LAS bf16_t*)(VTs + ((vc8 * 8 + 2 * j2 + 1) * 72 + vrow) * 2) = (bf16_t)(vraw[j2] >> 16); }
+        u32x4 qraw[2], kraw[2], vraw[4]; f32x4 glraw = {0.f, 0.f, 0.f, 0.f};
+#pragma unroll
+        for (int i = 0; i < 2; ++i) { const bf16_t* rp = proj + (t0 + 2 * kp + i) * 3328 + h * 128 + kc8 * 8; qraw[i] = *(const u32x4*)rp; kraw[i] = *(const u32x4*)(rp + 512); }
+#pragma unroll
+        for (int i = 0; i < 4; ++i) vraw[i] = *(const u32x4*)(proj + (t0 + 2 * vpp + (i & 1) + 32 * (i >> 1)) * 3328 + 1024 + h * 256 + vc8 * 8);
+        if (tid < 256) glraw = *(const f32x4*)(glow + (t0 + grow) * 16 + gc4 * 4);
+        if (tid < 256) *(LAS f32x4*)(GL + grow * 16 + gc4 * 4) = glraw;
+        __syncthreads();
+        float bs[16]; float run = 0.f;
+#pragma unroll
+        for (int i = 0; i < 16; ++i) { const int row = seg * 16 + i; float z = bg;
+            const f32x4 g0 = *(const LAS f32x4*)(GL + row * 16), g1 = *(const LAS f32x4*)(GL + row * 16 + 4), g2 = *(const LAS f32x4*)(GL + row * 16 + 8), g3 = *(const LAS f32x4*)(GL + row * 16 + 12);
+            z += g0[0] * wg[0] + g0[1] * wg[1] + g0[2] * wg[2] + g0[3] * wg[3] + g1[0] * wg[4] + g1[1] * wg[5] + g1[2] * wg[6] + g1[3] * wg[7]
+               + g2[0] * wg[8] + g2[1] * wg[9] + g2[2] * wg[10] + g2[3] * wg[11] + g3[0] * wg[12] + g3[1] * wg[13] + g3[2] * wg[14] + g3[3] * wg[15];
+            const float ls = fminf(z, 0.f) - __logf(1.f + __expf(-fabsf(z)));
+            run += ls * 0.0625f; bs[i] = run; }
+        SEG[seg * 128 + c] = run;
+        __syncthreads();
+        { float off = 0.f;
+#pragma unroll
+          for (int s = 0; s < 3; ++s) off += (s < seg) ? SEG[s * 128 + c] : 0.f;
+#pragma unroll
+          for (int i = 0; i < 16; ++i) LA[(seg * 16 + i) * 128 + c] = bs[i] + off;
+          if (seg == 3) BL[c] = bs[15] + off; }
+        __syncthreads();
+        {
+            const f32x4 l0 = *(const LAS f32x4*)(BL + kc8 * 8), l1 = *(const LAS f32x4*)(BL + kc8 * 8 + 4);
+            f32x4 ba0 = *(const LAS f32x4*)(LA + (2 * kp) * 128 + kc8 * 8), ba1 = *(const LAS f32x4*)(LA + (2 * kp) * 128 + kc8 * 8 + 4);
+            f32x4 bb0 = *(const LAS f32x4*)(LA + (2 * kp + 1) * 128 + kc8 * 8), bb1 = *(const LAS f32x4*)(LA + (2 * kp + 1) * 128 + kc8 * 8 + 4);
+            u32x4 qd0, kd0, qd1, kd1;
+            const int kcol = (kp ^ ((kc8 & 7) << 2)) * 4;
+#pragma unroll
+            for (int j2 = 0; j2 < 4; ++j2) {
+                const float bl_a = (j2 < 2) ? l0[2 * j2] : l1[2 * (j2 - 2)], bl_b = (j2 < 2) ? l0[2 * j2 + 1] : l1[2 * (j2 - 2) + 1];
+                const float a_a = (j2 < 2) ? ba0[2 * j2] : ba1[2 * (j2 - 2)], a_b = (j2 < 2) ? ba0[2 * j2 + 1] : ba1[2 * (j2 - 2) + 1];
+                const float b_a = (j2 < 2) ? bb0[2 * j2] : bb1[2 * (j2 - 2)], b_b = (j2 < 2) ? bb0[2 * j2 + 1] : bb1[2 * (j2 - 2) + 1];
+                const float q0a = lo_f(qraw[0][j2]), q0b = hi_f(qraw[0][j2]), k0a = lo_f(kraw[0][j2]), k0b = hi_f(kraw[0][j2]);
+                const float q1a = lo_f(qraw[1][j2]), q1b = hi_f(qraw[1][j2]), k1a = lo_f(kraw[1][j2]), k1b = hi_f(kraw[1][j2]);
+                qd0[j2] = pk2(q0a * qscale * __expf(a_a), q0b * qscale * __expf(a_b)); kd0[j2] = pk2(k0a * __expf(-a_a), k0b * __expf(-a_b));
+                qd1[j2] = pk2(q1a * qscale * __expf(b_a), q1b * qscale * __expf(b_b)); kd1[j2] = pk2(k1a * __expf(-b_a), k1b * __expf(-b_b));
+                *(LAS unsigned*)(KUT + (kc8 * 8 + 2 * j2) * 144 + kcol) = pk2(k0a * __expf(bl_a - a_a), k1a * __expf(bl_a - b_a));
+                *(LAS unsigned*)(KUT + (kc8 * 8 + 2 * j2 + 1) * 144 + kcol) = pk2(k0b * __expf(bl_b - a_b), k1b * __expf(bl_b - b_b));
             }
-            if (n < 63) GLA_LOAD(n + 1);
-            __syncthreads();
-            if (wid < 4) {
-                const int ti = wid >> 1, tj = wid & 1;
-                f32x16 acc;
-#pragma unroll
-                for (int q = 0; q < 16; ++q) acc[q] = 0.f;
-                if (tj <= ti) {
-#pragma unroll
-                    for (int ks = 0; ks < 8; ++ks) {
-                        const bf16x8 a = *(const LAS bf16x8*)(QD + ((32 * ti + r) * 136 + ks * 16 + 8 * hf) * 2);
-                        const bf16x8 bb = *(const LAS bf16x8*)(KD + ((32 * tj + r) * 136 + ks * 16 + 8 * hf) * 2);
-                        acc = MFMA32(a, bb, acc); }
-                }
-#pragma unroll
-                for (int q = 0; q < 16; ++q) { const int i = 32 * ti + crow(q, hf), j = 32 * tj + r;
-                    const float v = (j <= i) ? acc[q] : 0.f;
-                    *(LAS bf16_t*)(ATT + (i * 72 + j) * 2) = f2bf(v); }
-            } else {
-                const int dt = wid - 4;
-#pragma unroll
-                for (int q = 0; q < 16; ++q) Sacc[q] *= __expf(BL[32 * dt + crow(q, hf)]);
-#pragma unroll
-                for (int ks = 0; ks < 4; ++ks) {
-                    const bf16x8 a = *(const LAS bf16x8*)(KUT + ((32 * dt + r) * 72 + ks * 16 + 8 * hf) * 2);
-                    const bf16x8 bb = *(const LAS bf16x8*)(VTs + (r * 72 + ks * 16 + 8 * hf) * 2);
-                    Sacc = MFMA32(a, bb, Sacc); }
-            }
-            __syncthreads();
-            if (wid < 2) {
-                const int ti = wid;
-                f32x16 acc;
-#pragma unroll
-                for (int q = 0; q < 16; ++q) acc[q] = 0.f;
-#pragma unroll
-                for (int ks = 0; ks < 4; ++ks) {
-                    const bf16x8 a = *(const LAS bf16x8*)(ATT + ((32 * ti + r) * 72 + ks * 16 + 8 * hf) * 2);
-                    const bf16x8 bb = *(const LAS bf16x8*)(VTs + (r * 72 + ks * 16 + 8 * hf) * 2);
-                    acc = MFMA32(a, bb, acc); }
+            *(LAS u32x4*)(QD + ((2 * kp) * 136 + kc8 * 8) * 2) = qd0; *(LAS u32x4*)(KD + ((2 * kp) * 136 + kc8 * 8) * 2) = kd0;
+            *(LAS u32x4*)(QD + ((2 * kp + 1) * 136 + kc8 * 8) * 2) = qd1; *(LAS u32x4*)(KD + ((2 * kp + 1) * 136 + kc8 * 8) * 2) = kd1;
+        }
+        {
+            const int vcol0 = (vpp ^ ((vc8 & 7) << 2)) * 4, vcol1 = ((vpp + 16) ^ ((vc8 & 7) << 2)) * 4;
+#pragma unroll
+            for (int j2 = 0; j2 < 4; ++j2) {
+                *(LAS unsigned*)(VTs + (vc8 * 8 + 2 * j2) * 144 + vcol0) = (vraw[0][j2] & 0xffffu) | (vraw[1][j2] << 16);
+                *(LAS unsigned*)(VTs + (vc8 * 8 + 2 * j2 + 1) * 144 + vcol0) = (vraw[0][j2] >> 16) | (vraw[1][j2] & 0xffff0000u);
+                *(LAS unsigned*)(VTs + (vc8 * 8 + 2 * j2) * 144 + vcol1) = (vraw[2][j2] & 0xffffu) | (vraw[3][j2] << 16);
+                *(LAS unsigned*)(VTs + (vc8 * 8 + 2 * j2 + 1) * 144 + vcol1) = (vraw[2][j2] >> 16) | (vraw[3][j2] & 0xffff0000u); }
+        }
+        __syncthreads();
+        if (wid < 4) {
+            const int ti = wid >> 1, tj = wid & 1;
+            f32x16 acc;
+#pragma unroll
+            for (int q = 0; q < 16; ++q) acc[q] = 0.f;
+            if (tj <= ti) {
 #pragma unroll
                 for (int ks = 0; ks < 8; ++ks) {
                     const bf16x8 a = *(const LAS bf16x8*)(QD + ((32 * ti + r) * 136 + ks * 16 + 8 * hf) * 2);
-                    const bf16x8 bb = *(const LAS bf16x8*)(ST + (r * 136 + ks * 16 + 8 * hf) * 2);
+                    const bf16x8 bb = *(const LAS bf16x8*)(KD + ((32 * tj + r) * 136 + ks * 16 + 8 * hf) * 2);
                     acc = MFMA32(a, bb, acc); }
-#pragma unroll
-                for (int q = 0; q < 16; ++q) og[(t0 + 32 * ti + crow(q, hf)) * D + h * 256 + sl * 32 + r] = acc[q];
             }
+#pragma unroll
+            for (int q = 0; q < 16; ++q) { const int i = 32 * ti + crow(q, hf), j = 32 * tj + r;
+                const float v = (j <= i) ? acc[q] : 0.f;
+                *(LAS bf16_t*)(ATT + (i * 72 + j) * 2) = f2bf(v); }
+        }
+        {
+#pragma unroll
+            for (int i = 0; i < 2; ++i) { const int e = tid + 512 * i, row = e >> 4, c8 = e & 15;
+                *(u32x4*)(QDg + (size_t)ci * 8192 + row * 128 + c8 * 8) = *(const LAS u32x4*)(QD + (row * 136 + c8 * 8) * 2); }
+#pragma unroll
+            for (int i = 0; i < 2; ++i) { const int e = tid + 512 * i, row = e >> 3, c8 = e & 7;
+                *(u32x4*)(KUTg + (size_t)ci * 8192 + row * 64 + c8 * 8) = *(const LAS u32x4*)(KUT + row * 144 + 16 * (c8 ^ ((row >> 3) & 7))); }
+            bf16_t* vtg = gla_vt_ptr(p.ws, ci);
+#pragma unroll
+            for (int i = 0; i < 4; ++i) { const int e = tid + 512 * i, row = e >> 3, c8 = e & 7;
+                *(u32x4*)(vtg + row * 64 + c8 * 8) = *(const LAS u32x4*)(VTs + row * 144 + 16 * (c8 ^ ((row >> 3) & 7))); }
+            if (tid < 32) { const f32x4 bl = *(const LAS f32x4*)(BL + tid * 4); f32x4 d; d[0] = __expf(bl[0]); d[1] = __expf(bl[1]); d[2] = __expf(bl[2]); d[3] = __expf(bl[3]);
+                *(f32x4*)(DECg + (size_t)ci * 128 + tid * 4) = d; }
+        }
+        __syncthreads();
+        {
+            f32x16 acc0, acc1;
+#pragma unroll
+            for (int q = 0; q < 16; ++q) { acc0[q] = 0.f; acc1[q] = 0.f; }
+            const int dv = 32 * wid + r, sw = (dv >> 3) & 7;
+#pragma unroll
+            for (int ks = 0; ks < 4; ++ks) {
+                const bf16x8 a0 = *(const LAS bf16x8*)(ATT + (r * 72 + ks * 16 + 8 * hf) * 2);
+                const bf16x8 a1 = *(const LAS bf16x8*)(ATT + ((32 + r) * 72 + ks * 16 + 8 * hf) * 2);
+                const bf16x8 bb = *(const LAS bf16x8*)(VTs + dv * 144 + 16 * ((2 * ks + hf) ^ sw));
+                acc0 = MFMA32(a0, bb, acc0); acc1 = MFMA32(a1, bb, acc1); }
+#pragma unroll
+            for (int q = 0; q < 16; ++q) { og[(t0 + crow(q, hf)) * D + h * 256 + dv] = acc0[q]; og[(t0 + 32 + crow(q, hf)) * D + h * 256 + dv] = acc1[q]; }
+        }
+        __syncthreads();
+    }
+}
+
+DI void gla_scan_phase(LAS unsigned char* lds, const Prm& p) {
+    const int tid = lthread(), wid = __builtin_amdgcn_readfirstlane(tid >> 6), lane = tid & 63, r = lane & 31, hf = lane >> 5;
+    constexpr int BUF = 36352;
+    float* oint = (float*)(p.ws + OFF_BIG);
+    const bf16_t* QDg = (const bf16_t*)(p.ws + OFF_H); const bf16_t* KUTg = (const bf16_t*)(p.ws + OFF_H + (size_t)2048 * 16384); const float* DECg = (const float*)(p.ws + OFF_DEC);
+    for (int item = lblock(); item < 32; item += gridDim.x) {
+        const int b = item >> 2, h = item & 3;
+        const int ci0 = item * 64;
+        const int dv = 32 * wid + r;
+        f32x16 S[4];
+#pragma unroll
+        for (int t = 0; t < 4; ++t)
+#pragma unroll
+            for (int q = 0; q < 16; ++q) S[t][q] = 0.f;
+        u32x4 sq[2], sk[2]; f32x4 sd = {0.f, 0.f, 0.f, 0.f}; bf16x8 vf[4], vfn[4];
+        const int qrow = tid >> 4, qc8 = tid & 15;
+        const int krow = tid >> 3, kc8 = tid & 7;
+#define SCAN_LOAD(ci_) do { const bf16_t* qg_ = QDg + (size_t)(ci_) * 8192; const bf16_t* kg_ = KUTg + (size_t)(ci_) * 8192; \
+        sq[0] = *(const u32x4*)(qg_ + qrow * 128 + qc8 * 8); sq[1] = *(const u32x4*)(qg_ + (qrow + 32) * 128 + qc8 * 8); \
+        sk[0] = *(const u32x4*)(kg_ + krow * 64 + kc8 * 8); sk[1] = *(const u32x4*)(kg_ + (krow + 64) * 64 + kc8 * 8); \
+        if (tid < 32) sd = *(const f32x4*)(DECg + (size_t)(ci_) * 128 + tid * 4); } while (0)
+#define SCAN_STORE(buf_) do { LAS unsigned char* b_ = lds + (buf_) * BUF; \
+        *(LAS u32x4*)(b_ + (qrow * 136 + qc8 * 8) * 2) = sq[0]; *(LAS u32x4*)(b_ + ((qrow + 32) * 136 + qc8 * 8) * 2) = sq[1]; \
+        *(LAS u32x4*)(b_ + 17408 + (krow * 72 + kc8 * 8) * 2) = sk[0]; *(LAS u32x4*)(b_ + 17408 + ((krow + 64) * 72 + kc8 * 8) * 2) = sk[1]; \
+        if (tid < 32) *(LAS f32x4*)(b_ + 35840 + tid * 16) = sd; } while (0)
+#define SCAN_VLOAD(dst, ci_) do { const bf16_t* vg_ = gla_vt_ptr(p.ws, (ci_)) + dv * 64 + 8 * hf; \
+        _Pragma("unroll") for (int ks = 0; ks < 4; ++ks) dst[ks] = *(const bf16x8*)(vg_ + ks * 16); } while (0)
+        SCAN_LOAD(ci0); SCAN_VLOAD(vf, ci0); SCAN_STORE(0);
+        __syncthreads();
+        for (int n = 0; n < 64; ++n) {
+            const int cur = n & 1;
+            const bool more = (n + 1 < 64);
+            if (more) { SCAN_LOAD(ci0 + n + 1); SCAN_VLOAD(vfn, ci0 + n + 1); }
+            const LAS unsigned char* qb = lds + cur * BUF; const LAS unsigned char* kb = qb + 17408; const LAS float* db = (const LAS float*)(qb + 35840);
+            const size_t t0 = (size_t)b * SEQ + (size_t)n * 64;
+            float* op = oint + t0 * 1664 + h * 256 + dv;
+            f32x16 a0, a1;
+#pragma unroll
+            for (int q = 0; q < 16; ++q) { a0[q] = 0.f; a1[q] = 0.f; }
+#pragma unroll
+            for (int t = 0; t < 4; ++t)
+#pragma unroll
+                for (int s = 0; s < 2; ++s) {
+                    u32x4 sp;
+#pragma unroll
+                    for (int j2 = 0; j2 < 4; ++j2) sp[j2] = pk2(S[t][8 * s + 2 * j2], S[t][8 * s + 2 * j2 + 1]);
+                    const int dk0 = 32 * t + 16 * s + 4 * hf;
+                    const u32x2 l0 = *(const LAS u32x2*)(qb + (r * 136 + dk0) * 2), h0 = *(const LAS u32x2*)(qb + (r * 136 + dk0 + 8) * 2);
+                    const u32x2 l1 = *(const LAS u32x2*)(qb + ((32 + r) * 136 + dk0) * 2), h1 = *(const LAS u32x2*)(qb + ((32 + r) * 136 + dk0 + 8) * 2);
+                    u32x4 f0, f1; f0[0] = l0[0]; f0[1] = l0[1]; f0[2] = h0[0]; f0[3] = h0[1]; f1[0] = l1[0]; f1[1] = l1[1]; f1[2] = h1[0]; f1[3] = h1[1];
+                    a0 = MFMA32(__builtin_bit_cast(bf16x8, f0), __builtin_bit_cast(bf16x8, sp), a0);
+                    a1 = MFMA32(__builtin_bit_cast(bf16x8, f1), __builtin_bit_cast(bf16x8, sp), a1); }
+#pragma unroll
+            for (int q = 0; q < 16; ++q) { op[(size_t)crow(q, hf) * 1664] = a0[q]; op[(size_t)(32 + crow(q, hf)) * 1664] = a1[q]; }
+#pragma unroll
+            for (int t = 0; t < 4; ++t) {
+#pragma unroll
+                for (int g = 0; g < 4; ++g) { const f32x4 d4 = *(const LAS f32x4*)(db + 32 * t + 8 * g + 4 * hf);
+                    S[t][4 * g] *= d4[0]; S[t][4 * g + 1] *= d4[1]; S[t][4 * g + 2] *= d4[2]; S[t][4 * g + 3] *= d4[3]; }
+#pragma unroll
+                for (int ks = 0; ks < 4; ++ks) {
+                    const bf16x8 a = *(const LAS bf16x8*)(kb + ((32 * t + r) * 72 + ks * 16 + 8 * hf) * 2);
+                    S[t] = MFMA32(a, vf[ks], S[t]); }
+            }
+            if (more) { SCAN_STORE(cur ^ 1);
+#pragma unroll
+                for (int ks = 0; ks < 4; ++ks) vf[ks] = vfn[ks]; }
             __syncthreads();
-            if (wid >= 4) {
-                const int dt = wid - 4;
-#pragma unroll
-                for (int g = 0; g < 4; ++g) { u32x2 pk; pk[0] = pk2(Sacc[4 * g], Sacc[4 * g + 1]); pk[1] = pk2(Sacc[4 * g + 2], Sacc[4 * g + 3]);
-                    *(LAS u32x2*)(ST + (r * 136 + 32 * dt + 8 * g + 4 * hf) * 2) = pk; }
-            }
-        }
-#undef GLA_LOAD
-        __syncthreads();
+        }
+#undef SCAN_LOAD
+#undef SCAN_STORE
+#undef SCAN_VLOAD
     }
 }
 
@@ -766,7 +841,7 @@
       for (int rep = 0; rep < nrep; ++rep)
 #endif
         switch (ph) {
-        case 0: {
+        case PH_PRO: {
             mods_phase(lds, p);
             rope_tables(p);
             convert_w(lds, p.gla_w_in, 1024, 3088, (bf16_t*)(ws + OFF_WGIN), 3328, WM_GIN);
@@ -778,54 +853,55 @@
             convert_w(lds, p.w_mout, 1024, 1024, (bf16_t*)(ws + OFF_WMOUT), 1024, WM_ID);
             convert_ffn(lds, p, 0, 0);
         } break;
-        case 1: case 4: case 9: case 12: case 17: case 23: case 26: {
-            const int ps = (ph == 1) ? -1 : (ph == 4) ? 0 : (ph == 9) ? 1 : (ph == 12) ? 2 : (ph == 17) ? 3 : (ph == 23) ? 4 : 5;
+        case PH_ROW0: case PH_ROW1: case PH_ROW2: case PH_ROW3: case PH_ROW4: case PH_ROW5: case PH_ROW6: {
+            const int ps = (ph == PH_ROW0) ? -1 : (ph == PH_ROW1) ? 0 : (ph == PH_ROW2) ? 1 : (ph == PH_ROW3) ? 2 : (ph == PH_ROW4) ? 3 : (ph == PH_ROW5) ? 4 : 5;
             RowP a;
-            a.xin = (ph <= 4) ? p.x : p.out; a.y = nullptr; a.xout = p.out; a.rw = 0.f; a.gate = nullptr; a.gate_bs = 9216; a.g_post = nullptr;
+            a.xin = (ph <= PH_ROW1) ? p.x : p.out; a.y = nullptr; a.xout = p.out; a.rw = 0.f; a.gate = nullptr; a.gate_bs = 9216; a.g_post = nullptr;
             a.g1 = nullptr; a.sh1 = nullptr; a.sc1 = nullptr; a.bs1 = 9216; a.h1 = nullptr; a.g2 = nullptr; a.sh2 = nullptr; a.sc2 = nullptr; a.bs2 = 2048; a.h2 = nullptr;
             if (ps >= 0) { const int l = ps / 3, s = ps % 3; a.y = Y; a.rw = (s == 1) ? 1.f : 0.5f;
                 a.gate = mods + (size_t)l * 8 * 9216 + (3 * s + 2) * 1024; a.g_post = p.norm_g + ((l * 3 + s) * 2 + 1) * 1024; }
             const int pre = ps + 1;
             if (pre < 6) { const int l = pre / 3, s = pre % 3; a.h1 = H; a.g1 = p.norm_g + ((l * 3 + s) * 2) * 1024;
                 a.sh1 = mods + (size_t)l * 8 * 9216 + (3 * s) * 1024; a.sc1 = mods + (size_t)l * 8 * 9216 + (3 * s + 1) * 1024; }
-            if (ph == 12) { a.h2 = BIG; a.g2 = p.kv_g_in; a.sh2 = kvm; a.sc2 = kvm + 1024; }
+            if (ph == PH_ROW3) { a.h2 = BIG; a.g2 = p.kv_g_in; a.sh2 = kvm; a.sc2 = kvm + 1024; }
             rowwise_phase(a);
-            if (ph == 4) convert_ffn(lds, p, 0, 1);
-            if (ph == 12) convert_ffn(lds, p, 1, 0);
-            if (ph == 17) convert_ffn(lds, p, 1, 1);
+            if (ph == PH_ROW1) convert_ffn(lds, p, 0, 1);
+            if (ph == PH_ROW3) convert_ffn(lds, p, 1, 0);
+            if (ph == PH_ROW4) convert_ffn(lds, p, 1, 1);
         } break;
-        case 2: case 10: case 15: case 24: {
+        case PH_A_G1: case PH_B_G1: case PH_C_G1: case PH_D_G1: {
             pg8::Gemm g{H, (const bf16_t*)(ws + OFF_WGU), T, 5632, 1024}; pg8::StaticOrder S; S.init(T, 5632, G, cblk);
             pg8::EpiSwiglu E{BIG};
             pg8::gemm_phase<pg8::EpiSwiglu>(lds, g, S, E);
         } break;
-        case 3: case 11: case 16: case 25: case 8: case 22: case 13: {
+        case PH_A_G2: case PH_B_G2: case PH_C_G2: case PH_D_G2: case PH_GOUT: case PH_MOUT: case PH_KVA: {
             pg8::Gemm g; pg8::EpiF32 E;
-            if (ph == 8) { g = pg8::Gemm{H, (const bf16_t*)(ws + OFF_WGOUT), T, 1024, 1024}; E = pg8::EpiF32{Y, 1024}; }
-            else if (ph == 22) { g = pg8::Gemm{H, (const bf16_t*)(ws + OFF_WMOUT), T, 1024, 1024}; E = pg8::EpiF32{Y, 1024}; }
-            else if (ph == 13) { g = pg8::Gemm{BIG, (const bf16_t*)(ws + OFF_WKVA), T, 512, 1024}; E = pg8::EpiF32{Y, 512}; }
+            if (ph == PH_GOUT) { g = pg8::Gemm{H, (const bf16_t*)(ws + OFF_WGOUT), T, 1024, 1024}; E = pg8::EpiF32{Y, 1024}; }
+            else if (ph == PH_MOUT) { g = pg8::Gemm{H, (const bf16_t*)(ws + OFF_WMOUT), T, 1024, 1024}; E = pg8::EpiF32{Y, 1024}; }
+            else if (ph == PH_KVA) { g = pg8::Gemm{BIG, (const bf16_t*)(ws + OFF_WKVA), T, 512, 1024}; E = pg8::EpiF32{Y, 512}; }
             else { g = pg8::Gemm{BIG, (const bf16_t*)(ws + OFF_WDN), T, 1024, 2816}; E = pg8::EpiF32{Y, 1024}; }
             pg8::StaticOrder S; S.init(T, g.N, G, cblk);
             pg8::gemm_phase<pg8::EpiF32>(lds, g, S, E);
         } break;
-        case 5: case 20: {
+        case PH_GIN: case PH_UQ: {
             pg8::Gemm g; pg8::EpiBf16 E;
-            if (ph == 5) { g = pg8::Gemm{H, (const bf16_t*)(ws + OFF_WGIN), T, 3328, 1024}; E = pg8::EpiBf16{BIG, 3328, (float*)(ws + OFF_GLOW), 12}; }
+            if (ph == PH_GIN) { g = pg8::Gemm{H, (const bf16_t*)(ws + OFF_WGIN), T, 3328, 1024}; E = pg8::EpiBf16{BIG, 3328, (float*)(ws + OFF_GLOW), 12}; }
             else { g = pg8::Gemm{(const bf16_t*)(ws + OFF_Y + (size_t)T * 512 * 4), (const bf16_t*)(ws + OFF_WUQ), T, 1536, 384}; E = pg8::EpiBf16{(bf16_t*)(ws + OFF_BIG + (size_t)T * 2048 * 2), 1536, nullptr, -1}; }
             pg8::StaticOrder S; S.init(T, g.N, G, cblk);
             pg8::gemm_phase<pg8::EpiBf16>(lds, g, S, E);
         } break;
-        case 6: gla_phase(lds, p); break;
-        case 7: gla_gate_phase(p); break;
-        case 14: ckv_phase(p); break;
-        case 18: {
+        case PH_GLA_CHUNK: gla_chunk_phase(lds, p); break;
+        case PH_GLA_SCAN: gla_scan_phase(lds, p); break;
+        case PH_GLA_GATE: gla_gate_phase(p); break;
+        case PH_CKV: ckv_phase(p); break;
+        case PH_DQ_KVB: {
             { pg8::Gemm g{H, (const bf16_t*)(ws + OFF_WDQ), T, 512, 1024}; pg8::EpiF32 E{Y, 512}; pg8::StaticOrder S; S.init(T, 512, G, cblk);
               pg8::gemm_phase<pg8::EpiF32>(lds, g, S, E); }
             { pg8::Gemm g{(const bf16_t*)(ws + OFF_CKVN), (const bf16_t*)(ws + OFF_WKVB), T, 2048, 256}; pg8::EpiBf16 E{BIG, 2048, nullptr, -1}; pg8::StaticOrder S; S.init(T, 2048, G, cblk);
               pg8::gemm_phase<pg8::EpiBf16>(lds, g, S, E); }
         } break;
-        case 19: cq_phase(p); break;
-        case 21: attn_phase(lds, p); break;
+        case PH_CQ: cq_phase(p); break;
+        case PH_ATTN: attn_phase(lds, p); break;
         default: break;
         }
         if (ph + 1 < p.ph_hi) { if (p.ph_hi > NPH) grid.sync(); else xcd_barrier(xbar); }
```

Measured after the change: 4.680 ms. 8.6% less time.
